# Performance work log

Measured on AMD Instinct MI355X. Metric: run time of the kernel, lower is better.

Reference implementation:

```python
"""Hybrid diffusion / flow-matching trunk: DEPTH layers, context-prefix serving step.

Every layer uses the same weights for context and latent tokens:
  adaLN: (shift1, scale1, gate1, shift2, scale2, gate2) = SiLU(cond) @ w_ada[l] + b_ada[l]
         (cond = c_ctx for context tokens, c for latent tokens).
  sub-layer 1: RMSNorm -> modulate -> one combined input projection whose columns feed
    A  chunked spatial-gating MLP (8 groups x 128 ch, 128-position chunks, bidirectional),
    B  softmax attention, 8 heads x 128: latent queries use a 2-D neighbourhood window
       (min(8,ROWS) x 16, clamped, over the GRID_W=64 grid) with a learned 2-D relative
       bias and 2-D axial rotary, plus ALL context keys in one softmax; context queries
       attend to all context keys (no position),
    C  bidirectional HGRN2 (8 heads, key dim 128, value dim 128), chunkwise scans; latent
       scans start from the cached final context state of the same direction,
    and three per-channel sigmoid branch gates. Each branch is lifted to D_MODEL, gated,
    summed and sent through one output projection; post-RMSNorm; gated residual.
  sub-layer 2: RMSNorm -> modulate -> SwiGLU FFN -> post-RMSNorm -> gated residual.

Inputs: x_prompt (BATCH, SEQ, D), x_sample (DEC_BATCH, DEC_SEQ, D),
  cache_attn_k, cache_attn_v (DEC_BATCH, DEPTH, PAST_LEN, 8, 128),
  state_hgrn (DEC_BATCH, DEPTH, 2, 8, 128, 128)  [axis 2: forward, backward],
  c (DEC_BATCH, D), c_ctx (D,), then the weights.
Returns (y_prompt, y_sample, new_attn_k, new_attn_v, new_state_hgrn):
  y_prompt (BATCH, SEQ, D), y_sample (DEC_BATCH, DEC_SEQ, D),
  new_attn_k, new_attn_v (BATCH, DEPTH, SEQ, 8, 128),
  new_state_hgrn (BATCH, DEPTH, 2, 8, 128, 128).
"""
import jax, jax.numpy as jnp
from jax import lax

D_MODEL = 2048
BATCH = 32
SEQ = 256
DEPTH = 4
DEC_BATCH = 2
DEC_SEQ = 1024
PAST_LEN = 512

GRID_W = 64
A_GROUPS = 8
A_GROUP_DIM = 128
A_WIDTH = A_GROUPS * A_GROUP_DIM
A_CHUNK = 128
B_HEADS = 8
B_HEAD_DIM = 128
B_WIDTH = B_HEADS * B_HEAD_DIM
NB_ROWS_MAX = 8
NB_COLS = 16
ROPE_THETA = 10000.0
CTX_Q_BLOCK = 128
C_HEADS = 8
C_KEY_DIM = 128
C_VAL_DIM = 128
C_FWIDTH = C_HEADS * C_KEY_DIM
C_VWIDTH = C_HEADS * C_VAL_DIM
C_CHUNK = 32
D_FF = -(-8 * D_MODEL // (3 * 256)) * 256
NORM_EPS = 1e-6
NEG_INF = -1e30
IN_SIZES = (A_WIDTH, A_WIDTH, B_WIDTH, B_WIDTH, B_WIDTH, C_FWIDTH, C_FWIDTH, C_FWIDTH,
            C_VWIDTH, C_VWIDTH, D_MODEL, D_MODEL, D_MODEL)
IN_WIDTH = sum(IN_SIZES)


def rmsnorm(x, g=None):
    xf = x.astype(jnp.float32)
    y = xf * lax.rsqrt(jnp.mean(xf * xf, -1, keepdims=True) + NORM_EPS)
    if g is not None:
        y = y * g.astype(jnp.float32)
    return y.astype(x.dtype)


def layernorm_plain(x):
    xf = x.astype(jnp.float32)
    mu = jnp.mean(xf, -1, keepdims=True)
    var = jnp.mean(jnp.square(xf - mu), -1, keepdims=True)
    return ((xf - mu) * lax.rsqrt(var + NORM_EPS)).astype(x.dtype)


def split_cols(z):
    out, start = [], 0
    for size in IN_SIZES:
        out.append(z[..., start:start + size])
        start += size
    return out


def ada_mod(cond, w_ada_l, b_ada_l):
    m = jax.nn.silu(cond) @ w_ada_l + b_ada_l
    return jnp.split(m[:, None, :], 6, axis=-1)


def axial_rope(x):
    n, hd = x.shape[1], x.shape[-1]
    ax = hd // 2
    pos = jnp.arange(n)
    inv = ROPE_THETA ** (-jnp.arange(0, ax, 2, dtype=jnp.float32) / ax)

    def rot(xa, p):
        ang = p.astype(jnp.float32)[:, None] * inv[None, :]
        ang = jnp.concatenate([ang, ang], -1)[None, :, None, :]
        x1, x2 = jnp.split(xa, 2, axis=-1)
        return xa * jnp.cos(ang) + jnp.concatenate([-x2, x1], -1) * jnp.sin(ang)

    xf = x.astype(jnp.float32)
    out = jnp.concatenate([rot(xf[..., :ax], pos // GRID_W), rot(xf[..., ax:], pos % GRID_W)], -1)
    return out.astype(x.dtype)


def chunk_mlp(u, v, w_s, b_s):
    bsz, n, _ = u.shape
    u = jax.nn.gelu(u)
    v = layernorm_plain(jax.nn.gelu(v))
    vr = v.reshape(bsz, n // A_CHUNK, A_CHUNK, A_GROUPS, A_GROUP_DIM)
    z = jnp.einsum('gts,bnsgc->bntgc', w_s, vr) + b_s.T[:, :, None]
    return u * z.reshape(bsz, n, A_WIDTH)


def ctx_attention(q, k, v):
    bsz, n, h, hd = q.shape
    scale = hd ** -0.5
    qb = q.reshape(bsz, n // CTX_Q_BLOCK, CTX_Q_BLOCK, h, hd).swapaxes(0, 1)

    def block(q_blk):
        s = jnp.einsum('bqhd,blhd->bhql', q_blk, k).astype(jnp.float32) * scale
        p = jax.nn.softmax(s, axis=-1).astype(v.dtype)
        return jnp.einsum('bhql,blhd->bqhd', p, v)

    return lax.map(block, qb).swapaxes(0, 1).reshape(bsz, n, h, hd)


def nbhd_attention(q, k, v, k_ctx, v_ctx, rpb):
    bsz, n, h, hd = q.shape
    rows = n // GRID_W
    wr = min(NB_ROWS_MAX, rows)
    scale = hd ** -0.5
    grid = lambda t: t.reshape(bsz, rows, GRID_W, h, hd)
    qg, kg, vg = grid(q), grid(k), grid(v)
    cols = jnp.arange(GRID_W)
    c_start = jnp.clip(cols - NB_COLS // 2, 0, GRID_W - NB_COLS)
    col_ok = (cols[None, :] >= c_start[:, None]) & (cols[None, :] < c_start[:, None] + NB_COLS)
    dc_idx = jnp.clip(cols[None, :] - cols[:, None] + NB_COLS - 1, 0, 2 * NB_COLS - 2)
    rpb_cols = rpb[:, :, dc_idx]
    n_loc = wr * GRID_W

    def row_block(r):
        r_start = jnp.clip(r - wr // 2, 0, rows - wr)
        q_r = lax.dynamic_index_in_dim(qg, r, axis=1, keepdims=False)
        k_r = lax.dynamic_slice_in_dim(kg, r_start, wr, axis=1)
        v_r = lax.dynamic_slice_in_dim(vg, r_start, wr, axis=1)
        dr_idx = r_start + jnp.arange(wr) - r + NB_ROWS_MAX - 1
        bias = jnp.take(rpb_cols, dr_idx, axis=1).transpose(0, 2, 1, 3).astype(jnp.float32)
        s_loc = jnp.einsum('bqhd,bjkhd->bhqjk', q_r, k_r).astype(jnp.float32) * scale + bias[None]
        s_loc = jnp.where(col_ok[:, None, :], s_loc, NEG_INF)
        s_ctx = jnp.einsum('bqhd,blhd->bhql', q_r, k_ctx).astype(jnp.float32) * scale
        s = jnp.concatenate([s_loc.reshape(bsz, h, GRID_W, n_loc), s_ctx], -1)
        p = jax.nn.softmax(s, axis=-1).astype(v.dtype)
        p_loc = p[..., :n_loc].reshape(bsz, h, GRID_W, wr, GRID_W)
        return (jnp.einsum('bhqjk,bjkhd->bqhd', p_loc, v_r)
                + jnp.einsum('bhql,blhd->bqhd', p[..., n_loc:], v_ctx))

    o = lax.map(row_block, jnp.arange(rows))
    return o.swapaxes(0, 1).reshape(bsz, n, h, hd)


def hgrn_lower_bounds(lb_logits):
    p = jax.nn.softmax(lb_logits.astype(jnp.float32), axis=1)
    cs = jnp.cumsum(p, axis=1)
    return cs - cs[:, :1]


def hgrn_gates(z, lb):
    zf = z.astype(jnp.float32)
    log_f = jnp.logaddexp(jnp.log(lb), jnp.log1p(-lb) + jax.nn.log_sigmoid(zf))
    k = (1.0 - lb) * jax.nn.sigmoid(-zf)
    return log_f, k


def hgrn_scan(q, k, v, log_f, s0):
    bsz, n, h, _ = q.shape
    dv = v.shape[-1]
    nch = n // C_CHUNK

    def chunks(t):
        return t.astype(jnp.float32).reshape(bsz, nch, C_CHUNK, h, t.shape[-1]).swapaxes(0, 1)

    causal = jnp.tril(jnp.ones((C_CHUNK, C_CHUNK), dtype=bool))[None, :, :, None, None]

    def step(state, xs):
        qc, kc, vc, lf = xs
        b = jnp.cumsum(lf, axis=1)
        o_inter = jnp.einsum('bthd,bhde->bthe', qc * jnp.exp(b), state)
        decay = jnp.exp(jnp.where(causal, b[:, :, None] - b[:, None, :], -jnp.inf))
        attn = jnp.einsum('bthd,bshd,btshd->bhts', qc, kc, decay)
        o_intra = jnp.einsum('bhts,bshe->bthe', attn, vc)
        b_last = b[:, -1]
        state = (jnp.exp(b_last)[..., None] * state
                 + jnp.einsum('bshd,bshe->bhde', kc * jnp.exp(b_last[:, None] - b), vc))
        return state, o_inter + o_intra

    s_fin, o = lax.scan(step, s0.astype(jnp.float32), (chunks(q), chunks(k), chunks(v), chunks(log_f)))
    return o.swapaxes(0, 1).reshape(bsz, n, h, dv), s_fin


def hgrn_bidir(q, k_f, k_b, log_f_f, log_f_b, v, s0_f, s0_b):
    o_f, s_f = hgrn_scan(q, k_f, v, log_f_f, s0_f)
    rev = lambda t: jnp.flip(t, axis=1)
    o_b, s_b = hgrn_scan(rev(q), rev(k_b), rev(v), rev(log_f_b), s0_b)
    return o_f + rev(o_b), s_f, s_b


def swiglu(h, w_i, w_o):
    up, gate = jnp.split(h @ w_i, 2, axis=-1)
    return (jax.nn.silu(gate) * up) @ w_o


def trunk_layer(x, cond, p, lb, l, ctx):
    bsz, n, _ = x.shape
    sh1, sc1, g1, sh2, sc2, g2 = ada_mod(cond, p['w_ada'][l], p['b_ada'][l])
    gains = p['norm_g'][l]
    h = rmsnorm(x, gains[0]) * (1.0 + sc1) + sh1
    (a_u, a_v, b_q, b_k, b_v, c_q, c_ff, c_fb, c_i, c_g,
     gt_a, gt_b, gt_c) = split_cols(h @ p['w_in'][l])
    y_a = chunk_mlp(a_u, a_v, p['a_w'][l], p['a_b'][l])
    heads = lambda t: t.reshape(bsz, n, B_HEADS, B_HEAD_DIM)
    q, k, v = heads(b_q), heads(b_k), heads(b_v)
    if ctx is None:
        o_b = ctx_attention(q, k, v)
        s0_f = jnp.zeros((bsz, C_HEADS, C_KEY_DIM, C_VAL_DIM), jnp.float32)
        s0_b = s0_f
    else:
        k_ctx, v_ctx, s0_f, s0_b = ctx
        o_b = nbhd_attention(axial_rope(q), axial_rope(k), v, k_ctx, v_ctx, p['rpb'][l])
    y_b = o_b.reshape(bsz, n, B_WIDTH)
    chead = lambda t, d: t.reshape(bsz, n, C_HEADS, d)
    log_f_f, k_f = hgrn_gates(c_ff, lb[0, l])
    log_f_b, k_b = hgrn_gates(c_fb, lb[1, l])
    o_c, s_f, s_b = hgrn_bidir(chead(jax.nn.silu(c_q), C_KEY_DIM), chead(k_f, C_KEY_DIM), chead(k_b, C_KEY_DIM),
                               chead(log_f_f, C_KEY_DIM), chead(log_f_b, C_KEY_DIM), chead(c_i, C_VAL_DIM),
                               s0_f, s0_b)
    y_c = rmsnorm(o_c).reshape(bsz, n, C_VWIDTH).astype(x.dtype) * jax.nn.silu(c_g)
    merged = (jax.nn.sigmoid(gt_a) * (y_a @ p['w_up_a'][l])
              + jax.nn.sigmoid(gt_b) * (y_b @ p['w_up_b'][l])
              + jax.nn.sigmoid(gt_c) * (y_c @ p['w_up_c'][l]))
    x = x + g1 * rmsnorm(merged @ p['w_out'][l], gains[1])
    h2 = rmsnorm(x, gains[2]) * (1.0 + sc2) + sh2
    x = x + g2 * rmsnorm(swiglu(h2, p['w_ffn_in'][l], p['w_ffn_out'][l]), gains[3])
    if ctx is None:
        return x, (k, v, jnp.stack([s_f, s_b], axis=1))
    return x, None


def setup_inputs(seed: int = 0) -> dict:
    key = jax.random.key(seed)
    ks = jax.random.split(key, 22)
    nrm = lambda kk, shape, s: jax.random.normal(kk, shape, jnp.float32) * s
    return {
        'x_prompt': nrm(ks[0], (BATCH, SEQ, D_MODEL), 1.0),
        'x_sample': nrm(ks[1], (DEC_BATCH, DEC_SEQ, D_MODEL), 1.0),
        'cache_attn_k': nrm(ks[2], (DEC_BATCH, DEPTH, PAST_LEN, B_HEADS, B_HEAD_DIM), 1.0),
        'cache_attn_v': nrm(ks[3], (DEC_BATCH, DEPTH, PAST_LEN, B_HEADS, B_HEAD_DIM), 1.0),
        'state_hgrn': nrm(ks[4], (DEC_BATCH, DEPTH, 2, C_HEADS, C_KEY_DIM, C_VAL_DIM), 0.3),
        'c': nrm(ks[5], (DEC_BATCH, D_MODEL), 1.0),
        'c_ctx': nrm(ks[6], (D_MODEL,), 1.0),
        'w_ada': nrm(ks[7], (DEPTH, D_MODEL, 6 * D_MODEL), 0.5 * D_MODEL ** -0.5),
        'b_ada': nrm(ks[8], (DEPTH, 6 * D_MODEL), 0.02),
        'norm_g': 1.0 + nrm(ks[9], (DEPTH, 4, D_MODEL), 0.02),
        'w_in': nrm(ks[10], (DEPTH, D_MODEL, IN_WIDTH), D_MODEL ** -0.5),
        'a_spatial_w': nrm(ks[11], (DEPTH, A_GROUPS, A_CHUNK, A_CHUNK), A_CHUNK ** -0.5),
        'a_spatial_b': 1.0 + nrm(ks[12], (DEPTH, A_GROUPS, A_CHUNK), 0.1),
        'nb_rpb': nrm(ks[13], (DEPTH, B_HEADS, 2 * NB_ROWS_MAX - 1, 2 * NB_COLS - 1), 0.5),
        'hgrn_lb_logits': nrm(ks[14], (2, DEPTH, C_FWIDTH), 0.5),
        'w_up_a': nrm(ks[15], (DEPTH, A_WIDTH, D_MODEL), A_WIDTH ** -0.5),
        'w_up_b': nrm(ks[16], (DEPTH, B_WIDTH, D_MODEL), B_WIDTH ** -0.5),
        'w_up_c': nrm(ks[17], (DEPTH, C_VWIDTH, D_MODEL), C_VWIDTH ** -0.5),
        'w_out': nrm(ks[18], (DEPTH, D_MODEL, D_MODEL), D_MODEL ** -0.5),
        'w_ffn_in': nrm(ks[19], (DEPTH, D_MODEL, 2 * D_FF), D_MODEL ** -0.5),
        'w_ffn_out': nrm(ks[20], (DEPTH, D_FF, D_MODEL), D_FF ** -0.5),
    }


def reference(x_prompt, x_sample, cache_attn_k, cache_attn_v, state_hgrn, c, c_ctx,
              w_ada, b_ada, norm_g, w_in, a_spatial_w, a_spatial_b, nb_rpb, hgrn_lb_logits,
              w_up_a, w_up_b, w_up_c, w_out, w_ffn_in, w_ffn_out):
    p = {'w_ada': w_ada, 'b_ada': b_ada, 'norm_g': norm_g, 'w_in': w_in,
         'a_w': a_spatial_w, 'a_b': a_spatial_b, 'rpb': nb_rpb,
         'w_up_a': w_up_a, 'w_up_b': w_up_b, 'w_up_c': w_up_c, 'w_out': w_out,
         'w_ffn_in': w_ffn_in, 'w_ffn_out': w_ffn_out}
    lb = hgrn_lower_bounds(hgrn_lb_logits)

    y_prompt = x_prompt
    ks_, vs_, ss_ = [], [], []
    for l in range(DEPTH):
        y_prompt, (k_l, v_l, s_l) = trunk_layer(y_prompt, c_ctx[None, :], p, lb, l, None)
        ks_.append(k_l)
        vs_.append(v_l)
        ss_.append(s_l)
    new_attn_k = jnp.stack(ks_, axis=1)
    new_attn_v = jnp.stack(vs_, axis=1)
    new_state_hgrn = jnp.stack(ss_, axis=1)

    y_sample = x_sample
    for l in range(DEPTH):
        ctx = (cache_attn_k[:, l], cache_attn_v[:, l], state_hgrn[:, l, 0], state_hgrn[:, l, 1])
        y_sample, _ = trunk_layer(y_sample, c, p, lb, l, ctx)

    return (y_prompt, y_sample, new_attn_k, new_attn_v, new_state_hgrn)
```

## Files before the change

kernel.hip:

```cpp
#include <hip/hip_runtime.h>
#include <cstdio>
#include <cstdint>
namespace pg8 {
#define PG8_LAS __attribute__((address_space(3)))
typedef unsigned short bf16_t;
typedef short bf16x8 __attribute__((ext_vector_type(8)));
typedef float f32x4 __attribute__((ext_vector_type(4)));
typedef unsigned u32x4 __attribute__((ext_vector_type(4)));
constexpr int BM = 256, BK = 64, HALF = 128, HTB = HALF * BK * 2  , STAGE_BYTES = 8 * HTB, NXCD = 8, WGM = 8;

__host__ __device__ __forceinline__ int lds_byte(int r, int c) { const int st = (r >> 4) * 2 + (c >> 5), rr = r & 15, cc = c & 31, ob = rr * 64 + cc * 2; return st * 1024 + (ob ^ (((ob >> 9) & 1) << 5)); }
__host__ __device__ __forceinline__ void stage_rc(int b, int& R, int& C) { const int st = b / 1024, sb = b % 1024, swz = sb ^ (((sb >> 9) & 1) << 5); R = (st >> 1) * 16 + swz / 64; C = (st & 1) * 32 + (swz % 64) / 2; }
__host__ __device__ __forceinline__ int perm32(int rho) { const int n = rho >> 4, i = rho & 15; return 8 * (i >> 2) + 4 * n + (i & 3); }

struct Unit { int pm, pn, kq; };
struct SplitOrder {
    int G, c;
    __host__ __device__ void init(int G_, int c_) { G = G_; c = c_; }
    __host__ __device__ bool next(int i, Unit& u) const { const long L = (long)i * G + c; if (L >= 256) return false; const int t = (int)L >> 2; u.kq = (int)L & 3; u.pm = t & 7; u.pn = t >> 3; return true; }
    __device__ __forceinline__ void a_ready(const Unit&) const {}
    __device__ __forceinline__ void done(const Unit&) const {}
};
struct Gemm { const bf16_t* A; const bf16_t* Bt; int M, N, K, lda, ldb, koff; };

struct StaticOrder {
    int nM, nN, nwg, G, c;
    __host__ __device__ void init(int M, int N, int G_, int c_) { nM = M / BM; nN = N / BM; nwg = nM * nN; G = G_; c = c_; }
    __host__ __device__ bool next(int i, Unit& u) const {
        const long L = (long)i * G + c; if (L >= nwg) return false;
        int wgid = (int)L; { const int q = nwg / NXCD, r = nwg % NXCD, xcd = wgid % NXCD, off = wgid / NXCD; wgid = (xcd < r ? xcd * (q + 1) : r * (q + 1) + (xcd - r) * q) + off; }
        const int nig = WGM * nN, gid = wgid / nig, fm = gid * WGM, gsz = (nM - fm) < WGM ? (nM - fm) : WGM;
        u.pm = fm + ((wgid % nig) % gsz); u.pn = (wgid % nig) / gsz; u.kq = 0; return true;
    }
    __device__ __forceinline__ void a_ready(const Unit&) const {}
    __device__ __forceinline__ void done(const Unit&) const {}
};
template <class Epi, class Sched, bool ALIGN_EPI = false, bool SP2 = false>
__device__ __forceinline__ void gemm_phase(PG8_LAS unsigned char* lds, const Gemm g, const Sched& S, const Epi& E) {
    int tid_ = threadIdx.x; asm volatile("" : "+v"(tid_));
    const int tid = tid_, wid = __builtin_amdgcn_readfirstlane(tid >> 6), lane = tid & 63, wr = wid >> 2, wc = wid & 3, fr = lane & 15, fq = lane >> 4;
    const int K = g.K, nt = K / BK;
    unsigned voffA[2], voffB[2];
#pragma unroll
    for (int i = 0; i < 2; ++i) { int R, C; stage_rc(tid * 16 + i * 8192, R, C); const int Rb = Epi::PERM ? ((R & ~31) + perm32(R & 31)) : R;
        voffA[i] = (unsigned)(R * g.lda + C) * 2u; voffB[i] = (unsigned)(Rb * g.ldb + C) * 2u; }
    const size_t kstep = (size_t)(BK * 2);
    const size_t hstepA = (size_t)HALF * g.lda * 2, hstepB = (size_t)HALF * g.ldb * 2;
    const size_t tstepA = 2 * hstepA, tstepB = 2 * hstepB;
    const unsigned ldsw = (unsigned)wid * 1024u;
    const int aoff = lds_byte(wr * 64 + fr, fq * 8), boff = lds_byte(wc * 32 + fr, fq * 8);
#define PG8_SA(b, h) (((b) * 2 + (h)) * HTB)
#define PG8_SB(b, h) ((4 + (b) * 2 + (h)) * HTB)
#define PG8_STAGE(bufoff, gbase, voff) do { _Pragma("unroll") for (int _i = 0; _i < 2; ++_i) \
        __builtin_amdgcn_global_load_lds((const unsigned*)((const char*)(gbase) + (voff)[_i]), (PG8_LAS unsigned*)(lds + (bufoff) + ldsw + _i * 8192), 16, 0, 0); } while (0)
#define PG8_LDA(dst, b, h) do { _Pragma("unroll") for (int m = 0; m < 4; ++m) _Pragma("unroll") for (int k = 0; k < 2; ++k) dst[m][k] = *(const PG8_LAS bf16x8*)(lds + PG8_SA(b, h) + aoff + m * 2048 + k * 1024); } while (0)
#define PG8_LDB(dst, b, h) do { _Pragma("unroll") for (int n = 0; n < 2; ++n) _Pragma("unroll") for (int k = 0; k < 2; ++k) dst[n][k] = *(const PG8_LAS bf16x8*)(lds + PG8_SB(b, h) + boff + n * 2048 + k * 1024); } while (0)
#define PG8_MMA(ai, bj, At, Bt) do { __builtin_amdgcn_s_setprio(1); _Pragma("unroll") for (int m = 0; m < 4; ++m) _Pragma("unroll") for (int n = 0; n < 2; ++n) _Pragma("unroll") for (int k = 0; k < 2; ++k) \
        acc[ai][bj][m][n] = __builtin_amdgcn_mfma_f32_16x16x32_bf16(Bt[n][k], At[m][k], acc[ai][bj][m][n], 0, 0, 0); __builtin_amdgcn_s_setprio(0); } while (0)
#define PG8_WAIT_V(n) asm volatile("s_waitcnt vmcnt(" #n ")" ::: "memory")
#define PG8_WAIT_L(n) asm volatile("s_waitcnt lgkmcnt(" #n ")" ::: "memory")
#define PG8_BAR __builtin_amdgcn_s_barrier()
#define PG8_SCHED __builtin_amdgcn_sched_barrier(0)
    Unit cur, nxt; int ui = 0;
    if (!S.next(0, cur)) return;
    f32x4 acc[2][2][4][2];
#pragma unroll
    for (int a = 0; a < 2; ++a)
#pragma unroll
        for (int b = 0; b < 2; ++b)
#pragma unroll
            for (int m = 0; m < 4; ++m)
#pragma unroll
                for (int n = 0; n < 2; ++n) acc[a][b][m][n] = (f32x4){0.f, 0.f, 0.f, 0.f};
    bf16x8 At[4][2], B0[2][2], B1[2][2];
    const char* cA = (const char*)g.A + (size_t)cur.pm * tstepA + (size_t)cur.kq * g.koff; const char* cB = (const char*)g.Bt + (size_t)cur.pn * tstepB + (size_t)cur.kq * g.koff;
    S.a_ready(cur);
    if constexpr (SP2) {
        PG8_STAGE(PG8_SB(0, 0), cB, voffB); PG8_STAGE(PG8_SB(0, 1), cB + hstepB, voffB); PG8_STAGE(PG8_SA(0, 0), cA, voffA); PG8_STAGE(PG8_SA(0, 1), cA + hstepA, voffA);
        if (wr == 1) PG8_BAR;
        PG8_WAIT_V(2); PG8_BAR;
        PG8_STAGE(PG8_SB(1, 0), cB + kstep, voffB); PG8_STAGE(PG8_SA(1, 0), cA + kstep, voffA); PG8_STAGE(PG8_SB(1, 1), cB + hstepB + kstep, voffB);
        PG8_WAIT_V(6); PG8_BAR;
    } else {
        PG8_STAGE(PG8_SB(0, 0), cB, voffB); PG8_STAGE(PG8_SA(0, 0), cA, voffA); PG8_STAGE(PG8_SB(0, 1), cB + hstepB, voffB); PG8_STAGE(PG8_SA(0, 1), cA + hstepA, voffA);
        if (wr == 1) PG8_BAR;
        PG8_WAIT_V(4); PG8_BAR;
        PG8_STAGE(PG8_SB(1, 0), cB + kstep, voffB); PG8_STAGE(PG8_SA(1, 0), cA + kstep, voffA); PG8_STAGE(PG8_SB(1, 1), cB + hstepB + kstep, voffB);
        PG8_WAIT_V(6); PG8_BAR;
    }
    for (;;) {
        const bool has_next = S.next(ui + 1, nxt);
        const char* nA = has_next ? (const char*)g.A + (size_t)nxt.pm * tstepA + (size_t)nxt.kq * g.koff : cA; const char* nB = has_next ? (const char*)g.Bt + (size_t)nxt.pn * tstepB + (size_t)nxt.kq * g.koff : cB;
        for (int t = 0; t < nt; t += 2) {
            const bool last = (t == nt - 2);
            const char* a1 = cA + (size_t)(t + 1) * kstep;
            const char* a2 = last ? nA : cA + (size_t)(t + 2) * kstep; const char* b2 = last ? nB : cB + (size_t)(t + 2) * kstep;
            const char* a3 = a2 + kstep; const char* b3 = b2 + kstep;
            if (last && has_next) S.a_ready(nxt);
            if constexpr (Epi::HOOK) { if (t == Epi::H1 || t == Epi::H2) E.hook(acc, cur, t, wr, wc, fr, fq); }
            if constexpr (SP2) {
            PG8_LDB(B0, 0, 0); PG8_LDB(B1, 0, 1); PG8_SCHED; PG8_LDA(At, 0, 0); PG8_STAGE(PG8_SA(1, 1), a1 + hstepA, voffA);
            PG8_WAIT_V(8); PG8_WAIT_L(0); PG8_BAR; PG8_MMA(0, 0, At, B0); PG8_MMA(0, 1, At, B1); PG8_BAR; PG8_SCHED;
            PG8_LDA(At, 0, 1); PG8_STAGE(PG8_SB(0, 0), b2, voffB); PG8_STAGE(PG8_SB(0, 1), b2 + hstepB, voffB); PG8_STAGE(PG8_SA(0, 0), a2, voffA);
            PG8_WAIT_V(8); PG8_WAIT_L(0); PG8_BAR; PG8_MMA(1, 0, At, B0); PG8_MMA(1, 1, At, B1); PG8_BAR; PG8_SCHED;
            PG8_LDB(B0, 1, 0); PG8_LDB(B1, 1, 1); PG8_SCHED; PG8_LDA(At, 1, 0); PG8_STAGE(PG8_SA(0, 1), a2 + hstepA, voffA);
            PG8_WAIT_V(8); PG8_WAIT_L(0); PG8_BAR; PG8_MMA(0, 0, At, B0); PG8_MMA(0, 1, At, B1); PG8_BAR; PG8_SCHED;
            PG8_LDA(At, 1, 1); PG8_STAGE(PG8_SB(1, 0), b3, voffB); PG8_STAGE(PG8_SB(1, 1), b3 + hstepB, voffB); PG8_STAGE(PG8_SA(1, 0), a3, voffA);
            PG8_WAIT_V(8); PG8_WAIT_L(0); PG8_BAR; PG8_MMA(1, 0, At, B0); PG8_MMA(1, 1, At, B1); PG8_BAR; PG8_SCHED;
            } else {
            PG8_LDB(B0, 0, 0); PG8_SCHED; PG8_LDA(At, 0, 0); PG8_STAGE(PG8_SA(1, 1), a1 + hstepA, voffA);
            PG8_WAIT_L(8); PG8_BAR; PG8_WAIT_L(0); PG8_MMA(0, 0, At, B0); PG8_BAR; PG8_SCHED;
            PG8_LDB(B1, 0, 1); PG8_STAGE(PG8_SB(0, 0), b2, voffB);
            PG8_BAR; PG8_WAIT_L(0); PG8_MMA(0, 1, At, B1); PG8_BAR;
            PG8_LDA(At, 0, 1); PG8_STAGE(PG8_SA(0, 0), a2, voffA);
            PG8_BAR; PG8_WAIT_L(0); PG8_MMA(1, 0, At, B0); PG8_BAR; PG8_SCHED;
            PG8_STAGE(PG8_SB(0, 1), b2 + hstepB, voffB);
            PG8_WAIT_V(6); PG8_BAR; PG8_MMA(1, 1, At, B1); PG8_BAR;
            PG8_LDB(B0, 1, 0); PG8_SCHED; PG8_LDA(At, 1, 0); PG8_STAGE(PG8_SA(0, 1), a2 + hstepA, voffA);
            PG8_WAIT_L(8); PG8_BAR; PG8_WAIT_L(0); PG8_MMA(0, 0, At, B0); PG8_BAR; PG8_SCHED;
            PG8_LDB(B1, 1, 1); PG8_STAGE(PG8_SB(1, 0), b3, voffB);
            PG8_BAR; PG8_WAIT_L(0); PG8_MMA(0, 1, At, B1); PG8_BAR;
            PG8_LDA(At, 1, 1); PG8_STAGE(PG8_SA(1, 0), a3, voffA);
            PG8_BAR; PG8_WAIT_L(0); PG8_MMA(1, 0, At, B0); PG8_BAR; PG8_SCHED;
            PG8_STAGE(PG8_SB(1, 1), b3 + hstepB, voffB);
            PG8_WAIT_V(6); PG8_BAR; PG8_MMA(1, 1, At, B1); PG8_BAR;
            }
        }
        if constexpr (ALIGN_EPI) { if (wr == 0) PG8_BAR; }
        if constexpr (!Epi::AFTER_DRAIN) { E(acc, cur, wr, wc, fr, fq); S.done(cur); }
        if (!has_next) break;
#pragma unroll
        for (int a = 0; a < 2; ++a)
#pragma unroll
            for (int b = 0; b < 2; ++b)
#pragma unroll
                for (int m = 0; m < 4; ++m)
#pragma unroll
                    for (int n = 0; n < 2; ++n) acc[a][b][m][n] = (f32x4){0.f, 0.f, 0.f, 0.f};
        cur = nxt; cA = nA; cB = nB; ++ui;
        if constexpr (ALIGN_EPI) { if (wr == 1) PG8_BAR; }
    }
    PG8_WAIT_V(0);
    if constexpr (!ALIGN_EPI) { if (wr == 0) PG8_BAR; }
    PG8_BAR;
    if constexpr (Epi::AFTER_DRAIN) { E.fused(acc, cur, wr, wc, fr, fq, lds, wid, lane); S.done(cur); }
#undef PG8_SA
#undef PG8_SB
#undef PG8_STAGE
#undef PG8_LDA
#undef PG8_LDB
#undef PG8_MMA
#undef PG8_WAIT_V
#undef PG8_WAIT_L
#undef PG8_BAR
#undef PG8_SCHED
}
}

#define GAS __attribute__((address_space(1)))
#define LAS __attribute__((address_space(3)))
typedef unsigned short bf16;
typedef unsigned v4u __attribute__((ext_vector_type(4)));
typedef unsigned v2u __attribute__((ext_vector_type(2)));
typedef float f32x4 __attribute__((ext_vector_type(4)));

constexpr int DM = 2048, NCTX = 8192, NLAT = 2048, MTOK = 10240, DEPTH = 4;
constexpr int INW = 16384, DFF = 5632, NFI = 11264, YW = 3072;
constexpr float EPS = 1e-6f;
constexpr int NWAVES = 8, NTHR = 512;

constexpr size_t MiB = 1u << 20;
constexpr size_t WS_CTL = 0, CTL_ZERO_BYTES = 1 * MiB;
constexpr size_t WS_MOD = 1 * MiB;
constexpr size_t WS_LB = 2 * MiB;
constexpr size_t WS_ROPE = 2 * MiB + 65536;
constexpr size_t WS_WT = 4 * MiB;
constexpr size_t WL_ELEMS = 78643200;
constexpr size_t OFF_IN = 0, OFF_UP = 33554432, OFF_OUT = 39845888, OFF_FI = 44040192, OFF_FO = 67108864;
constexpr size_t WS_Z = 604 * MiB;
constexpr size_t WS_LOGF = 924 * MiB;
constexpr size_t WS_H = 1004 * MiB;
constexpr size_t WS_Y = 1044 * MiB;
constexpr size_t WS_OF = 1104 * MiB;
constexpr size_t WS_OB = 1144 * MiB;
constexpr size_t WS_TP = 1184 * MiB;
constexpr size_t TPQ = 2048 * 2048;
constexpr size_t WS_MG = 1264 * MiB;
constexpr size_t WS_T = 1304 * MiB;
constexpr size_t WS_ACT = 1384 * MiB;
constexpr size_t WS_END = 1494 * MiB;
constexpr int CW_BAR = 4096;
constexpr int CW_Q = 16384;
constexpr size_t OUT_Y = 0, OUT_K = 20971520, OUT_V = OUT_K + 33554432, OUT_S = OUT_V + 33554432, OUT_END = OUT_S + 33554432;

constexpr int LDS_BYTES = 155648;
constexpr int LDSCTL_OFF = 154624;

constexpr int PH_PRO = 0, PH_T1 = 1, PH_L0 = 2, PH_PER_LAYER = 9, PH_END = PH_L0 + DEPTH * PH_PER_LAYER;

struct Args {
    const float *x_prompt, *x_sample, *cache_k, *cache_v, *state, *c, *c_ctx, *w_ada, *b_ada, *norm_g, *w_in, *a_w, *a_b, *rpb, *lb_logits, *w_up_a, *w_up_b, *w_up_c, *w_out, *w_fi, *w_fo;
    float* out; unsigned char* ws; int ph_lo, ph_hi;
};

__device__ __forceinline__ float bf2f_lo(unsigned w) { return __uint_as_float(w << 16); }
__device__ __forceinline__ float bf2f_hi(unsigned w) { return __uint_as_float(w & 0xffff0000u); }
__device__ __forceinline__ unsigned f2bf(float f) { unsigned u = __float_as_uint(f); return (u + 0x7fffu + ((u >> 16) & 1u)) >> 16; }
__device__ __forceinline__ unsigned pk2(float lo, float hi) { return f2bf(lo) | (f2bf(hi) << 16); }
__device__ __forceinline__ void unpack8(const v4u w, float (&f)[8]) {
    f[0] = bf2f_lo(w.x); f[1] = bf2f_hi(w.x); f[2] = bf2f_lo(w.y); f[3] = bf2f_hi(w.y); f[4] = bf2f_lo(w.z); f[5] = bf2f_hi(w.z); f[6] = bf2f_lo(w.w); f[7] = bf2f_hi(w.w); }
__device__ __forceinline__ v4u pack8(const float (&f)[8]) { v4u w; w.x = pk2(f[0], f[1]); w.y = pk2(f[2], f[3]); w.z = pk2(f[4], f[5]); w.w = pk2(f[6], f[7]); return w; }
__device__ __forceinline__ float wave_sum(float v) {
#pragma unroll
    for (int o = 1; o < 64; o <<= 1) v += __shfl_xor(v, o);
    return v;
}
__device__ __forceinline__ float sigmoidf_(float x) { return 1.0f / (1.0f + __expf(-x)); }
__device__ __forceinline__ float siluf_(float x) { return x / (1.0f + __expf(-x)); }
__device__ __forceinline__ float gelu_tanh_(float x) { const float y = 1.5957691216057308f * (x + 0.044715f * x * x * x); return x / (1.0f + __expf(-y)); }

#define XB_TMO      128
#define XB_XCNT(j)  (256  + 64 * (j))
#define XB_XSUB(j)  (1280 + 64 * (j))
#define XB_XGEN(j)  (2304 + 64 * (j))
#define XB_TOP      3328
#define XB_TOPGEN   3392
#define XCD_BAR_WORDS 3456
#define XB_SPIN_CAP (1u << 18)
__device__ __forceinline__ unsigned xb_ld(unsigned* p)              { return __hip_atomic_load(p, __ATOMIC_RELAXED, __HIP_MEMORY_SCOPE_AGENT); }
__device__ __forceinline__ unsigned xb_add(unsigned* p, unsigned v) { return __hip_atomic_fetch_add(p, v, __ATOMIC_RELAXED, __HIP_MEMORY_SCOPE_AGENT); }
__device__ __forceinline__ unsigned xb_xcc_id() { return (unsigned)__builtin_amdgcn_s_getreg((3 << 11) | 20) & 0xFu; }
#define XB_SPIN(cond, bar) do { unsigned _sp = 0; while (cond) { __builtin_amdgcn_s_sleep(1); \
    if ((++_sp & 255u) == 0u) { if (xb_ld(&(bar)[XB_TMO])) break; if (_sp > XB_SPIN_CAP) { atomicAdd(&(bar)[XB_TMO], 1u); break; } } } } while (0)
struct XcdBarrier { unsigned* bar; unsigned x; volatile LAS unsigned* st; };
__device__ __forceinline__ XcdBarrier xcd_barrier_post(unsigned* bar, volatile LAS unsigned* st) {
    XcdBarrier b; b.bar = bar; b.x = xb_xcc_id(); b.st = st;
    if (threadIdx.x == 0) (void)xb_add(&bar[XB_XCNT(b.x)], 1u);
    return b;
}
__device__ __forceinline__ void xcd_barrier_complete(unsigned* bar, unsigned x, unsigned& nloc, unsigned& nx) {
    const unsigned G = gridDim.x * gridDim.y * gridDim.z;
    unsigned sum, cnt, mine, sp = 0u;
    for (;;) {
        sum = 0u; cnt = 0u; mine = 0u;
#pragma unroll
        for (unsigned j = 0; j < 16; ++j) { const unsigned c = xb_ld(&bar[XB_XCNT(j)]); sum += c; cnt += (c > 0u) ? 1u : 0u; mine = (j == x) ? c : mine; }
        if (sum == G) break;
        __builtin_amdgcn_s_sleep(1);
        if ((++sp & 255u) == 0u) { if (xb_ld(&bar[XB_TMO])) break; if (sp > XB_SPIN_CAP) { atomicAdd(&bar[XB_TMO], 1u); break; } }
    }
    nloc = mine > 0u ? mine : 1u; nx = cnt > 0u ? cnt : 1u;
}
__device__ __forceinline__ void xcd_barrier(const XcdBarrier& b) {
    asm volatile("s_waitcnt vmcnt(0)" ::: "memory");
    __syncthreads();
    if (threadIdx.x == 0) {
        unsigned* bar = b.bar;
        __builtin_amdgcn_s_waitcnt(0);
        unsigned nloc = b.st[0], nx = b.st[1];
        if (nloc == 0u) { xcd_barrier_complete(bar, b.x, nloc, nx); b.st[0] = nloc; b.st[1] = nx; }
        const unsigned old = xb_add(&bar[XB_XSUB(b.x)], 1u);
        const unsigned gen = old / nloc;
        if (old + 1u == (gen + 1u) * nloc) {
            __builtin_amdgcn_fence(__ATOMIC_RELEASE, "agent");
            asm volatile("s_waitcnt vmcnt(0)" ::: "memory");
            const unsigned og = xb_add(&bar[XB_TOP], 1u);
            const unsigned tg = og / nx;
            if (og + 1u == (tg + 1u) * nx) xb_add(&bar[XB_TOPGEN], 1u);
            else XB_SPIN(xb_ld(&bar[XB_TOPGEN]) == tg, bar);
            __builtin_amdgcn_fence(__ATOMIC_ACQUIRE, "agent");
            xb_add(&bar[XB_XGEN(b.x)], 1u);
            asm volatile("s_waitcnt vmcnt(0)" ::: "memory");
        } else {
            XB_SPIN(xb_ld(&bar[XB_XGEN(b.x)]) == gen, bar);
            __builtin_amdgcn_fence(__ATOMIC_ACQUIRE, "agent");
            asm volatile("s_waitcnt vmcnt(0)" ::: "memory");
        }
    }
    __syncthreads();
}

struct EpiIn {
    static constexpr bool PERM = true, AFTER_DRAIN = false, HOOK = false; static constexpr int H1 = -1, H2 = -1;
    bf16* Z; float* LOGF; const float* lbp  ; float* outK; float* outV;
    __device__ __forceinline__ void operator()(const f32x4 (&acc)[2][2][4][2], const pg8::Unit& u, int wr, int wc, int fr, int fq) const {
        const int seg = u.pn >> 2;
        const int row0 = u.pm * 256 + wr * 64 + fr, colt = u.pn * 256 + wc * 32 + 8 * fq;
#pragma unroll
        for (int ai = 0; ai < 2; ++ai)
#pragma unroll
            for (int m = 0; m < 4; ++m) {
                const int row = row0 + ai * 128 + m * 16;
#pragma unroll
                for (int bj = 0; bj < 2; ++bj) {
                    const int col = colt + bj * 128;
                    float v[8];
#pragma unroll
                    for (int j = 0; j < 4; ++j) { v[j] = acc[ai][bj][m][0][j]; v[4 + j] = acc[ai][bj][m][1][j]; }
                    if (seg == 6 || seg == 7) {
                        const float* lb = lbp + (seg - 6) * 4096 + (col - (seg == 6 ? 6144 : 7168));
                        float o[8];
#pragma unroll
                        for (int j = 0; j < 8; ++j) { const float b = lb[j]; o[j] = logf(b + (1.0f - b) * sigmoidf_(v[j])); }
                        float* dst = LOGF + (size_t)row * 2048 + (col - 6144);
                        *(f32x4*)dst = (f32x4){o[0], o[1], o[2], o[3]}; *(f32x4*)(dst + 4) = (f32x4){o[4], o[5], o[6], o[7]};
                    } else {
                        if (seg == 3 || seg == 4) {
                            if (row < NCTX) { float* dst = (seg == 3 ? outK : outV) + ((size_t)(row >> 8) * 1024 + (row & 255)) * 1024 + (col - (seg == 3 ? 3072 : 4096));
                                *(f32x4*)dst = (f32x4){v[0], v[1], v[2], v[3]}; *(f32x4*)(dst + 4) = (f32x4){v[4], v[5], v[6], v[7]}; }
                        } else if (seg == 0 || seg == 1) {
#pragma unroll
                            for (int j = 0; j < 8; ++j) v[j] = gelu_tanh_(v[j]);
                        } else if (seg == 5 || seg == 9) {
#pragma unroll
                            for (int j = 0; j < 8; ++j) v[j] = siluf_(v[j]);
                        } else if (seg >= 10) {
#pragma unroll
                            for (int j = 0; j < 8; ++j) v[j] = sigmoidf_(v[j]);
                        }
                        *(v4u*)(Z + (size_t)row * INW + col) = pack8(v);
                    }
                }
                asm volatile("" ::: "memory");
            }
    }
};
struct EpiUpK {
    static constexpr bool PERM = true, AFTER_DRAIN = false, HOOK = true; static constexpr int H1 = 16, H2 = 32;
    const bf16* Zg  ; bf16* MG;
    __device__ __forceinline__ void hook(f32x4 (&acc)[2][2][4][2], const pg8::Unit& u, int t, int wr, int wc, int fr, int fq) const {
        int frl = fr, fql = fq; asm volatile("" : "+v"(frl), "+v"(fql));
        const int row0 = u.pm * 256 + wr * 64 + frl, colt = u.pn * 256 + wc * 32 + 8 * fql;
        const bf16* zn = Zg + (t == 16 ? 0 : 2048);
#pragma unroll
        for (int ai = 0; ai < 2; ++ai)
#pragma unroll
            for (int m = 0; m < 4; ++m) {
                const size_t ro = (size_t)(row0 + ai * 128 + m * 16) * INW + colt;
#pragma unroll
                for (int bj = 0; bj < 2; ++bj) {
                    const v4u nw = *(const v4u*)(zn + ro + bj * 128), dw = *(const v4u*)(zn + 2048 + ro + bj * 128);
                    float gn[8], gd[8]; unpack8(nw, gn); unpack8(dw, gd);
#pragma unroll
                    for (int j = 0; j < 4; ++j) { acc[ai][bj][m][0][j] *= gn[j] * __builtin_amdgcn_rcpf(gd[j]); acc[ai][bj][m][1][j] *= gn[4 + j] * __builtin_amdgcn_rcpf(gd[4 + j]); }
                    asm volatile("" ::: "memory");
                }
            }
    }
    __device__ __forceinline__ void operator()(const f32x4 (&acc)[2][2][4][2], const pg8::Unit& u, int wr, int wc, int fr, int fq) const {
        const int row0 = u.pm * 256 + wr * 64 + fr, colt = u.pn * 256 + wc * 32 + 8 * fq;
#pragma unroll
        for (int ai = 0; ai < 2; ++ai)
#pragma unroll
            for (int m = 0; m < 4; ++m) {
                const int row = row0 + ai * 128 + m * 16;
#pragma unroll
                for (int bj = 0; bj < 2; ++bj) {
                    const int col = colt + bj * 128;
                    float g[8]; unpack8(*(const v4u*)(Zg + 4096 + (size_t)row * INW + col), g);
                    float v[8];
#pragma unroll
                    for (int j = 0; j < 4; ++j) { v[j] = acc[ai][bj][m][0][j] * g[j]; v[4 + j] = acc[ai][bj][m][1][j] * g[4 + j]; }
                    *(v4u*)(MG + (size_t)row * DM + col) = pack8(v);
                }
                asm volatile("" ::: "memory");
            }
    }
};
struct EpiF32P {
    static constexpr bool PERM = true, AFTER_DRAIN = false, HOOK = false; static constexpr int H1 = -1, H2 = -1;
    float* C; int ldc; size_t kq_stride;
    __device__ __forceinline__ void operator()(const f32x4 (&acc)[2][2][4][2], const pg8::Unit& u, int wr, int wc, int fr, int fq) const {
        const int row0 = u.pm * 256 + wr * 64 + fr, colt = u.pn * 256 + wc * 32 + 8 * fq;
#pragma unroll
        for (int ai = 0; ai < 2; ++ai)
#pragma unroll
            for (int m = 0; m < 4; ++m) {
                float* rp = C + (size_t)u.kq * kq_stride + (size_t)(row0 + ai * 128 + m * 16) * ldc + colt;
#pragma unroll
                for (int bj = 0; bj < 2; ++bj) { *(f32x4*)(rp + bj * 128) = acc[ai][bj][m][0]; *(f32x4*)(rp + bj * 128 + 4) = acc[ai][bj][m][1]; }
            }
    }
};
struct EpiSwi {
    static constexpr bool PERM = true, AFTER_DRAIN = false, HOOK = false; static constexpr int H1 = -1, H2 = -1;
    bf16* ACT;
    __device__ __forceinline__ void operator()(const f32x4 (&acc)[2][2][4][2], const pg8::Unit& u, int wr, int wc, int fr, int fq) const {
        const int row0 = u.pm * 256 + wr * 64 + fr, colt = u.pn * 128 + wc * 32 + 8 * fq;
#pragma unroll
        for (int ai = 0; ai < 2; ++ai)
#pragma unroll
            for (int m = 0; m < 4; ++m) {
                float v[8];
#pragma unroll
                for (int j = 0; j < 4; ++j) { v[j] = siluf_(acc[ai][1][m][0][j]) * acc[ai][0][m][0][j]; v[4 + j] = siluf_(acc[ai][1][m][1][j]) * acc[ai][0][m][1][j]; }
                *(v4u*)(ACT + (size_t)(row0 + ai * 128 + m * 16) * DFF + colt) = pack8(v);
            }
    }
};

struct Ctx {
    LAS unsigned char* lds; int tid, lane, wave, vcu, G;
};

__device__ __forceinline__ void cvt_item(const float* W, int N, int k0, int n0, bf16* dst, int dld, int drow0, int dcol0, LAS float* scr, int lane) {
    const float* src = W + (size_t)(k0 + (lane >> 4)) * N + n0 + 4 * (lane & 15);
    f32x4 v[16];
#pragma unroll
    for (int i = 0; i < 16; ++i) v[i] = *(const f32x4*)(src + (size_t)(4 * i) * N);
#pragma unroll
    for (int i = 0; i < 16; ++i) { LAS float* s = scr + (4 * i + (lane >> 4)) * 65 + 4 * (lane & 15); s[0] = v[i].x; s[1] = v[i].y; s[2] = v[i].z; s[3] = v[i].w; }
    asm volatile("s_waitcnt lgkmcnt(0)" ::: "memory");
    const int c = lane & 7;
#pragma unroll
    for (int j = 0; j < 8; ++j) { const int n = (lane >> 3) + 8 * j; const LAS float* s = scr + (8 * c) * 65 + n;
        v4u o; o.x = pk2(s[0 * 65], s[1 * 65]); o.y = pk2(s[2 * 65], s[3 * 65]); o.z = pk2(s[4 * 65], s[5 * 65]); o.w = pk2(s[6 * 65], s[7 * 65]);
        *(v4u*)(dst + (size_t)(drow0 + n) * dld + dcol0 + 8 * c) = o; }
    asm volatile("s_waitcnt lgkmcnt(0)" ::: "memory");
}
__device__ __forceinline__ void phase_prologue(const Args& a, const Ctx& F) {
    unsigned char* ws = a.ws;
    bf16* WT = (bf16*)(ws + WS_WT);
    {
        LAS float* scr = (LAS float*)(F.lds + F.wave * 16640);
        const int gw = F.vcu * NWAVES + F.wave, NGW = F.G * NWAVES;
        constexpr int IT_IN = 32 * 256, IT_UP = 16 * 32, IT_OUT = 32 * 32, IT_FI = 32 * 176, IT_FO = 88 * 32, IT_LAYER = IT_IN + 3 * IT_UP + IT_OUT + IT_FI + IT_FO;
        for (int it = gw; it < DEPTH * IT_LAYER; it += NGW) {
            const int l = it / IT_LAYER; int r = it % IT_LAYER;
            bf16* wl = WT + (size_t)l * WL_ELEMS;
            if (r < IT_IN) { const int kb = r / 256, nb = r % 256; cvt_item(a.w_in + (size_t)l * DM * INW, INW, 64 * kb, 64 * nb, wl + OFF_IN, DM, 64 * nb, 64 * kb, scr, F.lane); continue; }
            r -= IT_IN;
            if (r < 3 * IT_UP) { const int br = r / IT_UP, q = r % IT_UP, kb = q / 32, nb = q % 32;
                const float* w = (br == 0 ? a.w_up_a : (br == 1 ? a.w_up_b : a.w_up_c)) + (size_t)l * 1024 * DM;
                cvt_item(w, DM, 64 * kb, 64 * nb, wl + OFF_UP, YW, 64 * nb, 1024 * br + 64 * kb, scr, F.lane); continue; }
            r -= 3 * IT_UP;
            if (r < IT_OUT) { const int kb = r / 32, nb = r % 32; cvt_item(a.w_out + (size_t)l * DM * DM, DM, 64 * kb, 64 * nb, wl + OFF_OUT, DM, 64 * nb, 64 * kb, scr, F.lane); continue; }
            r -= IT_OUT;
            if (r < IT_FI) { const int kb = r / 176, nb = r % 176; const int n0 = 64 * nb;
                const int drow = (n0 < DFF) ? (256 * (n0 / 128) + (n0 % 128)) : (256 * ((n0 - DFF) / 128) + 128 + ((n0 - DFF) % 128));
                cvt_item(a.w_fi + (size_t)l * DM * NFI, NFI, 64 * kb, n0, wl + OFF_FI, DM, drow, 64 * kb, scr, F.lane); continue; }
            r -= IT_FI;
            { const int kb = r / 32, nb = r % 32; cvt_item(a.w_fo + (size_t)l * DFF * DM, DM, 64 * kb, 64 * nb, wl + OFF_FO, DFF, 64 * nb, 64 * kb, scr, F.lane); }
        }
    }
    __syncthreads();
    {
        LAS float* sc = (LAS float*)F.lds;
        LAS float* red = (LAS float*)(F.lds + 24576);
        float* MOD = (float*)(ws + WS_MOD);
        for (int i = F.tid; i < 3 * DM; i += NTHR) { const int ci = i / DM, k = i % DM; const float x = (ci == 0) ? a.c_ctx[k] : a.c[(ci - 1) * DM + k]; sc[i] = x / (1.0f + expf(-x)); }
        __syncthreads();
        const int cx = F.tid & 31, kg = F.tid >> 5;
        for (int u = F.vcu; u < 4 * 96; u += F.G) {
            const int l = u / 96, cb = u % 96;
            const float* wp = a.w_ada + ((size_t)l * DM + 128 * kg) * 12288 + 128 * cb + 4 * cx;
            f32x4 a0 = {0.f, 0.f, 0.f, 0.f}, a1 = a0, a2 = a0;
#pragma unroll 8
            for (int k = 0; k < 128; ++k) { const f32x4 w = *(const f32x4*)(wp + (size_t)k * 12288);
                const float s0 = sc[128 * kg + k], s1 = sc[DM + 128 * kg + k], s2 = sc[2 * DM + 128 * kg + k];
                a0 += w * s0; a1 += w * s1; a2 += w * s2; }
#pragma unroll
            for (int j = 0; j < 4; ++j) { red[(kg * 3 + 0) * 128 + 4 * cx + j] = a0[j]; red[(kg * 3 + 1) * 128 + 4 * cx + j] = a1[j]; red[(kg * 3 + 2) * 128 + 4 * cx + j] = a2[j]; }
            __syncthreads();
            if (F.tid < 384) { const int ci = F.tid / 128, col = F.tid % 128; float s = 0.f;
#pragma unroll
                for (int g = 0; g < 16; ++g) s += red[(g * 3 + ci) * 128 + col];
                MOD[(size_t)(l * 3 + ci) * 12288 + 128 * cb + col] = s + a.b_ada[l * 12288 + 128 * cb + col]; }
            __syncthreads();
        }
    }
    {
        float* LB = (float*)(ws + WS_LB); float* ROPE = (float*)(ws + WS_ROPE);
        for (int i = F.vcu * NTHR + F.tid; i < 2048; i += F.G * NTHR) {
            const int dir = i / 1024, f = i % 1024;
            float x[4], mx = -3.0e38f;
#pragma unroll
            for (int l = 0; l < 4; ++l) { x[l] = a.lb_logits[(dir * 4 + l) * 1024 + f]; mx = fmaxf(mx, x[l]); }
            float e[4], s = 0.f;
#pragma unroll
            for (int l = 0; l < 4; ++l) { e[l] = expf(x[l] - mx); s += e[l]; }
            float cs = 0.f;
#pragma unroll
            for (int l = 0; l < 4; ++l) { if (l > 0) cs += e[l] / s; LB[(dir * 4 + l) * 1024 + f] = cs; }
            const int p = i / 32, fi = i % 32;
            const float inv = powf(10000.0f, -(float)(2 * fi) / 64.0f), ang = (float)p * inv;
            ROPE[2 * i] = cosf(ang); ROPE[2 * i + 1] = sinf(ang);
        }
    }
}

__device__ __forceinline__ void rownorm_phase(const Args& a, const Ctx& F, bool first, const float* T, const float* gate  , const float* gpost,
                                              bool write_h, const float* gn, const float* scv, const float* shv  ) {
    float* X = a.out + OUT_Y; bf16* H = (bf16*)(a.ws + WS_H); const float* TP = (const float*)(a.ws + WS_TP);
    const int gw = F.vcu * NWAVES + F.wave, NGW = F.G * NWAVES;
    for (int m = gw; m < MTOK; m += NGW) {
        const int ci = (m < NCTX) ? 0 : 1 + ((m - NCTX) >> 10);
        const float* xr = first ? ((m < NCTX) ? a.x_prompt + (size_t)m * DM : a.x_sample + (size_t)(m - NCTX) * DM) : X + (size_t)m * DM;
        f32x4 x[8];
#pragma unroll
        for (int j = 0; j < 8; ++j) x[j] = *((const f32x4*)xr + F.lane + 64 * j);
        if (T) {
            f32x4 t[8]; float ss = 0.f;
#pragma unroll
            for (int j = 0; j < 8; ++j) {
                if (m < NCTX) t[j] = *((const f32x4*)(T + (size_t)m * DM) + F.lane + 64 * j);
                else { const f32x4* tp = (const f32x4*)(TP + (size_t)(m - NCTX) * DM) + F.lane + 64 * j; t[j] = (tp[0] + tp[TPQ / 4]) + (tp[2 * (TPQ / 4)] + tp[3 * (TPQ / 4)]); }
                ss += (t[j].x * t[j].x + t[j].y * t[j].y) + (t[j].z * t[j].z + t[j].w * t[j].w); }
            const float r = 1.0f / sqrtf(wave_sum(ss) * (1.0f / DM) + EPS);
#pragma unroll
            for (int j = 0; j < 8; ++j) { const f32x4 gp = *((const f32x4*)gpost + F.lane + 64 * j), gt = *((const f32x4*)(gate + (size_t)ci * 12288) + F.lane + 64 * j);
                x[j] += gt * (t[j] * r * gp); }
        }
        if (T || first) {
#pragma unroll
            for (int j = 0; j < 8; ++j) *((f32x4*)(X + (size_t)m * DM) + F.lane + 64 * j) = x[j];
        }
        if (write_h) {
            float ss = 0.f;
#pragma unroll
            for (int j = 0; j < 8; ++j) ss += (x[j].x * x[j].x + x[j].y * x[j].y) + (x[j].z * x[j].z + x[j].w * x[j].w);
            const float r = 1.0f / sqrtf(wave_sum(ss) * (1.0f / DM) + EPS);
#pragma unroll
            for (int j = 0; j < 8; ++j) { const f32x4 g = *((const f32x4*)gn + F.lane + 64 * j), s = *((const f32x4*)(scv + (size_t)ci * 12288) + F.lane + 64 * j), b = *((const f32x4*)(shv + (size_t)ci * 12288) + F.lane + 64 * j);
                const f32x4 h = x[j] * r * g * (s + 1.0f) + b;
                v2u w; w.x = pk2(h.x, h.y); w.y = pk2(h.z, h.w);
                *((v2u*)(H + (size_t)m * DM) + F.lane + 64 * j) = w; }
        }
    }
}

__device__ __forceinline__ void phase_ycnorm(const Args& a, const Ctx& F) {
    const float* OFp = (const float*)(a.ws + WS_OF); const float* OBp = (const float*)(a.ws + WS_OB);
    const bf16* Z = (const bf16*)(a.ws + WS_Z); bf16* Y = (bf16*)(a.ws + WS_Y);
    const int gw = F.vcu * NWAVES + F.wave, NGW = F.G * NWAVES;
    for (int m = gw; m < MTOK; m += NGW) {
        float o[16]; float ss = 0.f;
#pragma unroll
        for (int j = 0; j < 4; ++j) { const f32x4 p = *((const f32x4*)(OFp + (size_t)m * 1024 + 16 * F.lane) + j), q = *((const f32x4*)(OBp + (size_t)m * 1024 + 16 * F.lane) + j);
            const f32x4 s = p + q; o[4 * j] = s.x; o[4 * j + 1] = s.y; o[4 * j + 2] = s.z; o[4 * j + 3] = s.w; ss += (s.x * s.x + s.y * s.y) + (s.z * s.z + s.w * s.w); }
        ss += __shfl_xor(ss, 1); ss += __shfl_xor(ss, 2); ss += __shfl_xor(ss, 4);
        const float r = 1.0f / sqrtf(ss * (1.0f / 128.0f) + EPS);
        float g0[8], g1[8];
        unpack8(*(const v4u*)(Z + (size_t)m * INW + 9216 + 16 * F.lane), g0); unpack8(*(const v4u*)(Z + (size_t)m * INW + 9216 + 16 * F.lane + 8), g1);
        float y0[8], y1[8];
#pragma unroll
        for (int j = 0; j < 8; ++j) { y0[j] = o[j] * r * g0[j]; y1[j] = o[8 + j] * r * g1[j]; }
        *(v4u*)(Y + (size_t)m * YW + 2048 + 16 * F.lane) = pack8(y0); *(v4u*)(Y + (size_t)m * YW + 2048 + 16 * F.lane + 8) = pack8(y1);
    }
}

typedef short bf16x8 __attribute__((ext_vector_type(8)));
typedef short s16x4 __attribute__((ext_vector_type(4)));
typedef float f32x16 __attribute__((ext_vector_type(16)));
typedef __bf16 bf16x2_t __attribute__((ext_vector_type(2)));
typedef __bf16 bf16x4_t __attribute__((ext_vector_type(4)));
typedef float f32x2_t __attribute__((ext_vector_type(2)));
#define MFMA32(a, b, c) __builtin_amdgcn_mfma_f32_32x32x16_bf16((a), (b), (c), 0, 0, 0)
__device__ __forceinline__ unsigned cvtpk(float lo, float hi) { const f32x2_t v = {lo, hi}; return __builtin_bit_cast(unsigned, __builtin_convertvector(v, bf16x2_t)); }
__device__ __forceinline__ bf16x8 pack_regs(const f32x16& x, int s) {
    v4u p; p.x = cvtpk(x[8 * s], x[8 * s + 1]); p.y = cvtpk(x[8 * s + 2], x[8 * s + 3]); p.z = cvtpk(x[8 * s + 4], x[8 * s + 5]); p.w = cvtpk(x[8 * s + 6], x[8 * s + 7]);
    return __builtin_bit_cast(bf16x8, p);
}
__device__ __forceinline__ s16x4 tr_read(const LAS unsigned char* p) { return __builtin_bit_cast(s16x4, __builtin_amdgcn_ds_read_tr16_b64_v4bf16((LAS bf16x4_t*)p)); }
__device__ __forceinline__ bf16x8 tr_pair(const LAS unsigned char* lo, const LAS unsigned char* hi) { const s16x4 a = tr_read(lo), b = tr_read(hi); return __builtin_shufflevector(a, b, 0, 1, 2, 3, 4, 5, 6, 7); }
constexpr float ATT_SCALE = 0.08838834764831845f;
constexpr int KP = 272, VP = 320;
constexpr int ATT_K_OFF = 0, ATT_V_OFF = 256 * KP, ATT_RPB_OFF = ATT_V_OFF + 256 * VP;
struct AttnW { f32x16 O[4]; float m, l; };
template <int MODE, bool QLDS>
__device__ __forceinline__ void attn_tile(AttnW& W, const bf16x8 (&qf)[8], const LAS unsigned char* Ql, const LAS unsigned char* Kl, const LAS unsigned char* Vl, int kt0, int lane, const LAS float* rpb_row, int kc0, int qc) {
    const int r = lane & 31, h = lane >> 5;
    f32x16 sacc;
#pragma unroll
    for (int i = 0; i < 16; ++i) sacc[i] = 0.f;
    const LAS unsigned char* kp = Kl + (kt0 + r) * KP + 16 * h;
#pragma unroll
    for (int ks = 0; ks < 8; ++ks) { const bf16x8 a = *(const LAS bf16x8*)(kp + 32 * ks); const bf16x8 q = QLDS ? *(const LAS bf16x8*)(Ql + 32 * ks) : qf[ks]; sacc = MFMA32(a, q, sacc); }
    float mt = -1.0e30f;
    if (MODE == 1) {
        const int c_start = min(max(qc - 8, 0), 48);
        const int kb = kc0 + 4 * h - c_start;
        const LAS float* bp = rpb_row + (kc0 + 4 * h - qc + 15);
#pragma unroll
        for (int i = 0; i < 16; ++i) { const int off = (i & 3) + 8 * (i >> 2); const bool ok = (unsigned)(kb + off) < 16u;
            const float bias = bp[ok ? off : (qc - kc0 - 4 * h)];
            const float v = ok ? (sacc[i] * ATT_SCALE + bias) : -1.0e30f; sacc[i] = v; mt = fmaxf(mt, v); }
    } else {
#pragma unroll
        for (int i = 0; i < 16; ++i) { sacc[i] *= ATT_SCALE; mt = fmaxf(mt, sacc[i]); }
    }
    mt = fmaxf(mt, __shfl_xor(mt, 32));
    const float mn = fmaxf(W.m, mt), alpha = __expf(W.m - mn);
    float ls = 0.f;
#pragma unroll
    for (int i = 0; i < 16; ++i) { const float e = (MODE == 1 && sacc[i] < -1.0e29f) ? 0.f : __expf(sacc[i] - mn); sacc[i] = e; ls += e; }
    ls += __shfl_xor(ls, 32);
    W.l = W.l * alpha + ls; W.m = mn;
    if (__any(alpha != 1.0f)) {
#pragma unroll
        for (int dt = 0; dt < 4; ++dt)
#pragma unroll
            for (int i = 0; i < 16; ++i) W.O[dt][i] *= alpha;
    }
    const bf16x8 pb0 = pack_regs(sacc, 0), pb1 = pack_regs(sacc, 1);
    const int g = (lane >> 4) & 1, q4 = (lane & 15) >> 2, p4 = lane & 3;
    const LAS unsigned char* vp = Vl + (kt0 + 4 * h + q4) * VP + 32 * g + 8 * p4;
#pragma unroll
    for (int dt = 0; dt < 4; ++dt) {
        const bf16x8 v0 = tr_pair(vp + 64 * dt, vp + 64 * dt + 8 * VP);
        const bf16x8 v1 = tr_pair(vp + 64 * dt + 16 * VP, vp + 64 * dt + 24 * VP);
        W.O[dt] = MFMA32(v0, pb0, W.O[dt]); W.O[dt] = MFMA32(v1, pb1, W.O[dt]);
    }
}
__device__ __forceinline__ void attn_init(AttnW& W) {
    W.m = -1.0e30f; W.l = 0.f;
#pragma unroll
    for (int dt = 0; dt < 4; ++dt)
#pragma unroll
        for (int i = 0; i < 16; ++i) W.O[dt][i] = 0.f;
}
__device__ __forceinline__ void attn_store_dt(const f32x16& O, float inv, bf16* yrow, int dt, int h) {
#pragma unroll
    for (int g4 = 0; g4 < 4; ++g4) { v2u w; w.x = cvtpk(O[4 * g4] * inv, O[4 * g4 + 1] * inv); w.y = cvtpk(O[4 * g4 + 2] * inv, O[4 * g4 + 3] * inv);
        *(v2u*)(yrow + 32 * dt + 8 * g4 + 4 * h) = w; }
}

__device__ __forceinline__ void unitAttnCtx(const Args& a, const Ctx& F, int unit) {
    const int hd = unit & 7, b = unit >> 3;
    const bf16* Z = (const bf16*)(a.ws + WS_Z); bf16* Y = (bf16*)(a.ws + WS_Y);
    const LAS unsigned char* Kl = F.lds + ATT_K_OFF; const LAS unsigned char* Vl = F.lds + ATT_V_OFF;
    for (int p = F.tid; p < 4096; p += NTHR) { const int key = p >> 4, c16 = p & 15; const bf16* src = Z + (size_t)(b * 256 + key) * INW + hd * 128 + 8 * c16;
        *(LAS v4u*)(F.lds + ATT_K_OFF + key * KP + 16 * c16) = *(const v4u*)(src + 3072); *(LAS v4u*)(F.lds + ATT_V_OFF + key * VP + 16 * c16) = *(const v4u*)(src + 4096); }
    AttnW W; attn_init(W); bf16x8 qf[8];
    const int r = F.lane & 31, h = F.lane >> 5;
    const int mq = b * 256 + 32 * F.wave + r;
    { const bf16* qp = Z + (size_t)mq * INW + 2048 + hd * 128 + 8 * h;
#pragma unroll
      for (int ks = 0; ks < 8; ++ks) qf[ks] = __builtin_bit_cast(bf16x8, *(const v4u*)(qp + 16 * ks)); }
    __syncthreads();
#pragma unroll 1
    for (int kt = 0; kt < 8; ++kt) attn_tile<0, false>(W, qf, nullptr, Kl, Vl, 32 * kt, F.lane, nullptr, 0, 0);
    const float inv = 1.0f / W.l;
    bf16* yrow = Y + (size_t)mq * YW + 1024 + hd * 128;
#pragma unroll
    for (int dt = 0; dt < 4; ++dt) attn_store_dt(W.O[dt], inv, yrow, dt, h);
    __syncthreads();
}
constexpr int LQ_OFF = 0, LK_OFF = 64 * KP, LV_OFF = LK_OFF + 128 * KP, LRPB_OFF = LV_OFF + 128 * VP;
__device__ __forceinline__ void unitAttnLat(const Args& a, const Ctx& F, int l, int unit) {
    const int gr = unit & 15, hd = (unit >> 4) & 7, b = unit >> 7;
    const bf16* Z = (const bf16*)(a.ws + WS_Z); bf16* Y = (bf16*)(a.ws + WS_Y);
    const float* ROPE = (const float*)(a.ws + WS_ROPE);
    const LAS unsigned char* Kl = F.lds + LK_OFF; const LAS unsigned char* Vl = F.lds + LV_OFF; LAS float* rp = (LAS float*)(F.lds + LRPB_OFF);
    const int r = F.lane & 31, h = F.lane >> 5, qh = F.wave & 1, kt = F.wave >> 1;
    const int qc = 32 * qh + r;
    const int r_start = min(max(gr - 4, 0), 8);
    const int mq = NCTX + b * 1024 + gr * 64 + qc;
    __syncthreads();
    for (int i = F.tid; i < 15 * 31; i += NTHR) rp[i] = a.rpb[(size_t)(l * 8 + hd) * 465 + i];
    {
        const int qq = F.tid >> 3, half = (F.tid >> 2) & 1, sp = F.tid & 3, pos = half ? qq : gr;
        const bf16* src = Z + (size_t)(NCTX + b * 1024 + gr * 64 + qq) * INW + 2048 + hd * 128 + 64 * half + 8 * sp;
        const float* rt = ROPE + 2 * (pos * 32 + 8 * sp);
        float x[8], y[8], lo[8], hi[8]; unpack8(*(const v4u*)src, x); unpack8(*(const v4u*)(src + 32), y);
#pragma unroll
        for (int j4 = 0; j4 < 4; ++j4) { const f32x4 cssn = *(const f32x4*)(rt + 4 * j4);
            lo[2 * j4] = x[2 * j4] * cssn.x - y[2 * j4] * cssn.y; hi[2 * j4] = y[2 * j4] * cssn.x + x[2 * j4] * cssn.y;
            lo[2 * j4 + 1] = x[2 * j4 + 1] * cssn.z - y[2 * j4 + 1] * cssn.w; hi[2 * j4 + 1] = y[2 * j4 + 1] * cssn.z + x[2 * j4 + 1] * cssn.w; }
        LAS unsigned char* d = F.lds + LQ_OFF + qq * KP + 2 * (64 * half + 8 * sp);
        *(LAS v4u*)d = pack8(lo); *(LAS v4u*)(d + 64) = pack8(hi);
    }
    AttnW W; attn_init(W);
    const LAS unsigned char* Ql = F.lds + LQ_OFF + qc * KP + 16 * h;
    const bf16x8 qdummy[8] = {};
#pragma unroll 1
    for (int chn = 0; chn < 8; ++chn) {
        __syncthreads();
        if (chn < 4) {
#pragma unroll 1
            for (int job = F.tid; job < 1024; job += NTHR) {
                const int key = job >> 3, half = (job >> 2) & 1, sp = job & 3;
                const int kr = r_start + 2 * chn + (key >> 6), kc = key & 63, pos = half ? kc : kr;
                const bf16* src = Z + (size_t)(NCTX + b * 1024 + kr * 64 + kc) * INW + 3072 + hd * 128 + 64 * half + 8 * sp;
                const float* rt = ROPE + 2 * (pos * 32 + 8 * sp);
                float x[8], y[8], lo[8], hi[8]; unpack8(*(const v4u*)src, x); unpack8(*(const v4u*)(src + 32), y);
#pragma unroll
                for (int j4 = 0; j4 < 4; ++j4) { const f32x4 cssn = *(const f32x4*)(rt + 4 * j4);
                    lo[2 * j4] = x[2 * j4] * cssn.x - y[2 * j4] * cssn.y; hi[2 * j4] = y[2 * j4] * cssn.x + x[2 * j4] * cssn.y;
                    lo[2 * j4 + 1] = x[2 * j4 + 1] * cssn.z - y[2 * j4 + 1] * cssn.w; hi[2 * j4 + 1] = y[2 * j4 + 1] * cssn.z + x[2 * j4 + 1] * cssn.w; }
                LAS unsigned char* d = F.lds + LK_OFF + key * KP + 2 * (64 * half + 8 * sp);
                *(LAS v4u*)d = pack8(lo); *(LAS v4u*)(d + 64) = pack8(hi);
            }
#pragma unroll 2
            for (int p = F.tid; p < 2048; p += NTHR) { const int key = p >> 4, c16 = p & 15; const int kr = r_start + 2 * chn + (key >> 6), kc = key & 63;
                *(LAS v4u*)(F.lds + LV_OFF + key * VP + 16 * c16) = *(const v4u*)(Z + (size_t)(NCTX + b * 1024 + kr * 64 + kc) * INW + 4096 + hd * 128 + 8 * c16); }
        } else {
#pragma unroll 2
            for (int p = F.tid; p < 2048; p += NTHR) { const int key = p >> 4, c16 = p & 15;
                const size_t off = ((size_t)(b * 4 + l) * 512 + 128 * (chn - 4) + key) * 1024 + hd * 128 + 8 * c16;
                const f32x4 k0 = *(const f32x4*)(a.cache_k + off), k1 = *(const f32x4*)(a.cache_k + off + 4), v0 = *(const f32x4*)(a.cache_v + off), v1 = *(const f32x4*)(a.cache_v + off + 4);
                v4u kw, vw; kw.x = cvtpk(k0.x, k0.y); kw.y = cvtpk(k0.z, k0.w); kw.z = cvtpk(k1.x, k1.y); kw.w = cvtpk(k1.z, k1.w);
                vw.x = cvtpk(v0.x, v0.y); vw.y = cvtpk(v0.z, v0.w); vw.z = cvtpk(v1.x, v1.y); vw.w = cvtpk(v1.z, v1.w);
                *(LAS v4u*)(F.lds + LK_OFF + key * KP + 16 * c16) = kw; *(LAS v4u*)(F.lds + LV_OFF + key * VP + 16 * c16) = vw; }
        }
        __syncthreads();
        if (chn < 4) {
            const int kr = r_start + 2 * chn + (kt >> 1), dr = kr - gr + 7;
            attn_tile<1, true>(W, qdummy, Ql, Kl, Vl, 32 * kt, F.lane, rp + dr * 31, 32 * (kt & 1), qc);
        } else {
            attn_tile<0, true>(W, qdummy, Ql, Kl, Vl, 32 * kt, F.lane, nullptr, 0, 0);
        }
    }
    __syncthreads();
    LAS float* ML = (LAS float*)F.lds; LAS float* OB = (LAS float*)(F.lds + 4096);
    ML[(F.wave * 2 + 0) * 64 + F.lane] = W.m; ML[(F.wave * 2 + 1) * 64 + F.lane] = W.l;
#pragma unroll
    for (int dt = 0; dt < 4; ++dt)
#pragma unroll
        for (int i = 0; i < 16; ++i) OB[(F.wave * 64 + dt * 16 + i) * 64 + F.lane] = W.O[dt][i];
    __syncthreads();
    {
        float mi[4], li[4], mt = -1.0e30f;
#pragma unroll
        for (int k = 0; k < 4; ++k) { const int w2 = 2 * k + qh; mi[k] = ML[(w2 * 2 + 0) * 64 + F.lane]; li[k] = ML[(w2 * 2 + 1) * 64 + F.lane]; mt = fmaxf(mt, mi[k]); }
        float wk[4], lt = 0.f;
#pragma unroll
        for (int k = 0; k < 4; ++k) { wk[k] = __expf(mi[k] - mt); lt += wk[k] * li[k]; }
        const float inv = 1.0f / lt;
#pragma unroll
        for (int k = 0; k < 4; ++k) wk[k] *= inv;
        bf16* yrow = Y + (size_t)mq * YW + 1024 + hd * 128 + 32 * kt + 4 * h;
#pragma unroll
        for (int g4 = 0; g4 < 4; ++g4) {
            float o[4];
#pragma unroll
            for (int i = 0; i < 4; ++i) { float sacc = 0.f;
#pragma unroll
                for (int k = 0; k < 4; ++k) sacc += wk[k] * OB[((2 * k + qh) * 64 + kt * 16 + 4 * g4 + i) * 64 + F.lane];
                o[i] = sacc; }
            v2u w; w.x = cvtpk(o[0], o[1]); w.y = cvtpk(o[2], o[3]);
            *(v2u*)(yrow + 8 * g4) = w;
            asm volatile("" ::: "memory");
        }
    }
    __syncthreads();
}

constexpr int AW_OFF = 0, AV_OFF = 128 * KP, AST_OFF = AV_OFF + 128 * VP;
__device__ __forceinline__ void unitA(const Args& a, const Ctx& F, int l, int unit) {
    const int ch = unit >> 3, g = unit & 7, m0 = ch * 128;
    const bf16* Z = (const bf16*)(a.ws + WS_Z); bf16* Y = (bf16*)(a.ws + WS_Y);
    LAS float* st = (LAS float*)(F.lds + AST_OFF);
    __syncthreads();
#pragma unroll 4
    for (int i = 0; i < 16; ++i) {
        const int s = 16 * F.wave + i;
        const bf16* rp = Z + (size_t)(m0 + s) * INW + 1024 + 16 * F.lane;
        float x0[8], x1[8]; unpack8(*(const v4u*)rp, x0); unpack8(*(const v4u*)(rp + 8), x1);
        float sm = 0.f, sq = 0.f;
#pragma unroll
        for (int j = 0; j < 8; ++j) { sm += x0[j] + x1[j]; sq += x0[j] * x0[j] + x1[j] * x1[j]; }
        sm = wave_sum(sm); sq = wave_sum(sq);
        const float mean = sm * (1.0f / 1024.0f), var = fmaxf(sq * (1.0f / 1024.0f) - mean * mean, 0.f);
        if (F.lane == 0) { st[s] = mean; st[128 + s] = 1.0f / sqrtf(var + EPS); }
    }
    {
        const int t = F.tid >> 2, s0 = 32 * (F.tid & 3);
        const float* wp = a.a_w + ((size_t)(l * 8 + g) * 128 + t) * 128 + s0;
#pragma unroll
        for (int q = 0; q < 4; ++q) { const f32x4 w0 = *(const f32x4*)(wp + 8 * q), w1 = *(const f32x4*)(wp + 8 * q + 4);
            v4u o; o.x = cvtpk(w0.x, w0.y); o.y = cvtpk(w0.z, w0.w); o.z = cvtpk(w1.x, w1.y); o.w = cvtpk(w1.z, w1.w);
            *(LAS v4u*)(F.lds + AW_OFF + t * KP + 2 * (s0 + 8 * q)) = o; }
    }
    __syncthreads();
    {
        const int s = F.tid >> 2, c0 = 32 * (F.tid & 3);
        const float mean = st[s], rstd = st[128 + s];
        const bf16* rp = Z + (size_t)(m0 + s) * INW + 1024 + 128 * g + c0;
#pragma unroll
        for (int q = 0; q < 4; ++q) { float x[8]; unpack8(*(const v4u*)(rp + 8 * q), x);
#pragma unroll
            for (int j = 0; j < 8; ++j) x[j] = (x[j] - mean) * rstd;
            *(LAS v4u*)(F.lds + AV_OFF + s * VP + 2 * (c0 + 8 * q)) = pack8(x); }
    }
    __syncthreads();
    const int lane = F.lane, r = lane & 31, h = lane >> 5, gq = (lane >> 4) & 1, q4 = (lane & 15) >> 2, p4 = lane & 3;
    const int ttile = F.wave & 3, ct0 = 2 * (F.wave >> 2);
    f32x16 acc[2];
#pragma unroll
    for (int c2 = 0; c2 < 2; ++c2)
#pragma unroll
        for (int i = 0; i < 16; ++i) acc[c2][i] = 0.f;
    {
        const LAS unsigned char* wp = F.lds + AW_OFF + (32 * ttile + r) * KP + 16 * h;
        const LAS unsigned char* vp = F.lds + AV_OFF + (8 * h + q4) * VP + 2 * (32 * ct0 + 16 * gq) + 8 * p4;
#pragma unroll
        for (int ks = 0; ks < 8; ++ks) {
            const bf16x8 wb = *(const LAS bf16x8*)(wp + 32 * ks);
#pragma unroll
            for (int c2 = 0; c2 < 2; ++c2) {
                const LAS unsigned char* v0 = vp + 16 * ks * VP + 64 * c2;
                acc[c2] = MFMA32(tr_pair(v0, v0 + 4 * VP), wb, acc[c2]);
            }
        }
    }
    {
        const int t = 32 * ttile + r; const float bsv = a.a_b[(l * 8 + g) * 128 + t];
        const bf16* up = Z + (size_t)(m0 + t) * INW + 128 * g + 4 * h; bf16* yp = Y + (size_t)(m0 + t) * YW + 128 * g + 4 * h;
#pragma unroll
        for (int c2 = 0; c2 < 2; ++c2)
#pragma unroll
            for (int g4 = 0; g4 < 4; ++g4) {
                const int c = 32 * (ct0 + c2) + 8 * g4;
                const v2u uw = *(const v2u*)(up + c);
                v2u o; o.x = cvtpk(bf2f_lo(uw.x) * (acc[c2][4 * g4] + bsv), bf2f_hi(uw.x) * (acc[c2][4 * g4 + 1] + bsv));
                o.y = cvtpk(bf2f_lo(uw.y) * (acc[c2][4 * g4 + 2] + bsv), bf2f_hi(uw.y) * (acc[c2][4 * g4 + 3] + bsv));
                *(v2u*)(yp + c) = o;
            }
    }
    __syncthreads();
}

constexpr int HG_QD = 0, HG_KD = 32 * KP, HG_KL = 2 * 32 * KP, HG_V = HG_KL + 32 * VP, HG_TOT = HG_V + 32 * VP, HG_G = HG_TOT + 2048, HG_DIR = HG_G + 512;
__device__ __forceinline__ void unitHgrn(const Args& a, const Ctx& F, int l, bool lat, int b, int hd) {
    const bf16* Z = (const bf16*)(a.ws + WS_Z); const float* LOGF = (const float*)(a.ws + WS_LOGF); bf16* Y = (bf16*)(a.ws + WS_Y);
    const int dir = F.wave >> 2, w4 = F.wave & 3, tl = F.tid & 255, lane = F.lane, r = lane & 31, h = lane >> 5;
    float* Og = (float*)(a.ws + (dir ? WS_OB : WS_OF));
    LAS unsigned char* base = F.lds + dir * HG_DIR;
    const int n = lat ? 1024 : 256, mbase = lat ? NCTX + b * 1024 : b * 256, nch = n >> 5;
    const int tt = tl >> 3, dc = tl & 7;
    const int ttw = lane >> 3;
    f32x16 S[4];
    if (lat) {
        const float* sp = a.state + ((((size_t)b * 4 + l) * 2 + dir) * 8 + hd) * 16384 + 32 * w4 + r;
#pragma unroll
        for (int dt = 0; dt < 4; ++dt)
#pragma unroll
            for (int i = 0; i < 16; ++i) S[dt][i] = sp[(size_t)(32 * dt + (i & 3) + 8 * (i >> 2) + 4 * h) * 128];
    } else {
#pragma unroll
        for (int dt = 0; dt < 4; ++dt)
#pragma unroll
            for (int i = 0; i < 16; ++i) S[dt][i] = 0.f;
    }
    v4u pq[2], pv[2]; f32x4 pf[4];
    {   const size_t m = (size_t)(mbase + (dir ? (n - 1 - tt) : tt));
        const bf16* zr = Z + m * INW + hd * 128 + 16 * dc; const float* fr = LOGF + m * 2048 + dir * 1024 + hd * 128 + 16 * dc;
        pq[0] = *(const v4u*)(zr + 5120); pq[1] = *(const v4u*)(zr + 5128); pv[0] = *(const v4u*)(zr + 8192); pv[1] = *(const v4u*)(zr + 8200);
#pragma unroll
        for (int j = 0; j < 4; ++j) pf[j] = *(const f32x4*)(fr + 4 * j); }
    __syncthreads();
#pragma unroll 1
    for (int c = 0; c < nch; ++c) {
        float bl[16], q[16];
        { float t0[8], t1[8]; unpack8(pq[0], t0); unpack8(pq[1], t1);
#pragma unroll
          for (int j = 0; j < 8; ++j) { q[j] = t0[j]; q[8 + j] = t1[j]; } }
#pragma unroll
        for (int j = 0; j < 16; ++j) bl[j] = pf[j >> 2][j & 3];
        const v4u vraw0 = pv[0], vraw1 = pv[1];
        float lf[16];
#pragma unroll
        for (int j = 0; j < 16; ++j) lf[j] = bl[j];
#pragma unroll
        for (int sh = 8; sh < 64; sh <<= 1) {
#pragma unroll
            for (int j = 0; j < 16; ++j) { const float o = __shfl_up(bl[j], sh); bl[j] += (lane >= sh) ? o : 0.f; }
        }
        LAS float* TOT = (LAS float*)(base + HG_TOT);
        if (ttw == 7) {
#pragma unroll
            for (int j4 = 0; j4 < 4; ++j4) *(LAS f32x4*)(TOT + w4 * 128 + 16 * dc + 4 * j4) = (f32x4){bl[4 * j4], bl[4 * j4 + 1], bl[4 * j4 + 2], bl[4 * j4 + 3]};
        }
        __syncthreads();
        float bC[16];
#pragma unroll
        for (int j = 0; j < 16; ++j) bC[j] = 0.f;
#pragma unroll
        for (int w = 0; w < 4; ++w) {
#pragma unroll
            for (int j4 = 0; j4 < 4; ++j4) { const f32x4 tv = *(const LAS f32x4*)(TOT + w * 128 + 16 * dc + 4 * j4);
#pragma unroll
                for (int jj = 0; jj < 4; ++jj) { bC[4 * j4 + jj] += tv[jj]; if (w < w4) bl[4 * j4 + jj] += tv[jj]; } }
        }
        {
            float qd[16], kd[16], kl[16];
#pragma unroll
            for (int j = 0; j < 16; ++j) { const float k = 1.0f - __expf(lf[j]); qd[j] = q[j] * __expf(bl[j]); kd[j] = k * __expf(fminf(-bl[j], 80.0f)); kl[j] = k * __expf(bC[j] - bl[j]); }
            float t0[8], t1[8];
#pragma unroll
            for (int j = 0; j < 8; ++j) { t0[j] = qd[j]; t1[j] = qd[8 + j]; }
            *(LAS v4u*)(base + HG_QD + tt * KP + 32 * dc) = pack8(t0); *(LAS v4u*)(base + HG_QD + tt * KP + 32 * dc + 16) = pack8(t1);
#pragma unroll
            for (int j = 0; j < 8; ++j) { t0[j] = kd[j]; t1[j] = kd[8 + j]; }
            *(LAS v4u*)(base + HG_KD + tt * KP + 32 * dc) = pack8(t0); *(LAS v4u*)(base + HG_KD + tt * KP + 32 * dc + 16) = pack8(t1);
#pragma unroll
            for (int j = 0; j < 8; ++j) { t0[j] = kl[j]; t1[j] = kl[8 + j]; }
            *(LAS v4u*)(base + HG_KL + tt * VP + 32 * dc) = pack8(t0); *(LAS v4u*)(base + HG_KL + tt * VP + 32 * dc + 16) = pack8(t1);
            *(LAS v4u*)(base + HG_V + tt * VP + 32 * dc) = vraw0; *(LAS v4u*)(base + HG_V + tt * VP + 32 * dc + 16) = vraw1;
            if (tt == 31) {
#pragma unroll
                for (int j4 = 0; j4 < 4; ++j4) *(LAS f32x4*)(base + HG_G + 4 * (16 * dc + 4 * j4)) = (f32x4){__expf(bC[4 * j4]), __expf(bC[4 * j4 + 1]), __expf(bC[4 * j4 + 2]), __expf(bC[4 * j4 + 3])};
            }
        }
        if (c + 1 < nch) {
            const int p = 32 * (c + 1) + tt; const size_t m = (size_t)(mbase + (dir ? (n - 1 - p) : p));
            const bf16* zr = Z + m * INW + hd * 128 + 16 * dc; const float* fr = LOGF + m * 2048 + dir * 1024 + hd * 128 + 16 * dc;
            pq[0] = *(const v4u*)(zr + 5120); pq[1] = *(const v4u*)(zr + 5128); pv[0] = *(const v4u*)(zr + 8192); pv[1] = *(const v4u*)(zr + 8200);
#pragma unroll
            for (int j = 0; j < 4; ++j) pf[j] = *(const f32x4*)(fr + 4 * j);
        }
        __syncthreads();
        const int g = (lane >> 4) & 1, q4 = (lane & 15) >> 2, p4 = lane & 3;
        f32x16 X;
#pragma unroll
        for (int i = 0; i < 16; ++i) X[i] = 0.f;
        {   const LAS unsigned char* kp = base + HG_KD + r * KP + 16 * h; const LAS unsigned char* qp = base + HG_QD + r * KP + 16 * h;
#pragma unroll
            for (int ks = 0; ks < 8; ++ks) X = MFMA32(*(const LAS bf16x8*)(kp + 32 * ks), *(const LAS bf16x8*)(qp + 32 * ks), X); }
#pragma unroll
        for (int i = 0; i < 16; ++i) { const int srow = (i & 3) + 8 * (i >> 2) + 4 * h; X[i] = (srow <= r) ? X[i] : 0.f; }
        f32x16 O;
#pragma unroll
        for (int i = 0; i < 16; ++i) O[i] = 0.f;
        {
            const LAS unsigned char* vp = base + HG_V + (4 * h + q4) * VP + 2 * (32 * w4 + 16 * g) + 8 * p4;
            O = MFMA32(pack_regs(X, 0), tr_pair(vp, vp + 8 * VP), O);
            O = MFMA32(pack_regs(X, 1), tr_pair(vp + 16 * VP, vp + 24 * VP), O);
        }
        {
            const LAS unsigned char* qp = base + HG_QD + r * KP + 8 * h;
#pragma unroll
            for (int dt = 0; dt < 4; ++dt)
#pragma unroll
                for (int st = 0; st < 2; ++st) {
                    const s16x4 lo = *(const LAS s16x4*)(qp + 2 * (32 * dt + 16 * st)), hi = *(const LAS s16x4*)(qp + 2 * (32 * dt + 16 * st + 8));
                    O = MFMA32(__builtin_shufflevector(lo, hi, 0, 1, 2, 3, 4, 5, 6, 7), pack_regs(S[dt], st), O);
                }
        }
        {
            const LAS float* G = (const LAS float*)(base + HG_G);
            const LAS unsigned char* vp = base + HG_V + (8 * h + q4) * VP + 2 * (32 * w4 + 16 * g) + 8 * p4;
            const bf16x8 vb0 = tr_pair(vp, vp + 4 * VP), vb1 = tr_pair(vp + 16 * VP, vp + 20 * VP);
#pragma unroll
            for (int dt = 0; dt < 4; ++dt) {
#pragma unroll
                for (int g4 = 0; g4 < 4; ++g4) { const f32x4 gv = *(const LAS f32x4*)(G + 32 * dt + 8 * g4 + 4 * h);
#pragma unroll
                    for (int jj = 0; jj < 4; ++jj) S[dt][4 * g4 + jj] *= gv[jj]; }
                const LAS unsigned char* kp = base + HG_KL + (8 * h + q4) * VP + 2 * (32 * dt + 16 * g) + 8 * p4;
                S[dt] = MFMA32(tr_pair(kp, kp + 4 * VP), vb0, S[dt]);
                S[dt] = MFMA32(tr_pair(kp + 16 * VP, kp + 20 * VP), vb1, S[dt]);
            }
        }
        {
#pragma unroll
            for (int i = 0; i < 16; ++i) { const int t = 32 * c + (i & 3) + 8 * (i >> 2) + 4 * h; const int pos = dir ? (n - 1 - t) : t;
                Og[(size_t)(mbase + pos) * 1024 + hd * 128 + 32 * w4 + r] = O[i]; }
        }
        __syncthreads();
    }
    if (!lat) {
        float* so = a.out + OUT_S + ((((size_t)b * 4 + l) * 2 + dir) * 8 + hd) * 16384 + 32 * w4 + r;
#pragma unroll
        for (int dt = 0; dt < 4; ++dt)
#pragma unroll
            for (int i = 0; i < 16; ++i) so[(size_t)(32 * dt + (i & 3) + 8 * (i >> 2) + 4 * h) * 128] = S[dt][i];
    }
    __syncthreads();
    {
        const float* OFp = (const float*)(a.ws + WS_OF); const float* OBp = (const float*)(a.ws + WS_OB);
        const int e16 = 16 * (F.tid & 7);
        for (int t0 = 0; t0 < n; t0 += 64) {
            const size_t m = (size_t)(mbase + t0 + (F.tid >> 3));
            float o[16]; float ss = 0.f;
#pragma unroll
            for (int j = 0; j < 4; ++j) { const f32x4 p = *((const f32x4*)(OFp + m * 1024 + hd * 128 + e16) + j), qv = *((const f32x4*)(OBp + m * 1024 + hd * 128 + e16) + j);
                const f32x4 sv = p + qv; o[4 * j] = sv.x; o[4 * j + 1] = sv.y; o[4 * j + 2] = sv.z; o[4 * j + 3] = sv.w; ss += (sv.x * sv.x + sv.y * sv.y) + (sv.z * sv.z + sv.w * sv.w); }
            ss += __shfl_xor(ss, 1); ss += __shfl_xor(ss, 2); ss += __shfl_xor(ss, 4);
            const float rn = 1.0f / sqrtf(ss * (1.0f / 128.0f) + EPS);
            float g0[8], g1[8];
            unpack8(*(const v4u*)(Z + m * INW + 9216 + hd * 128 + e16), g0); unpack8(*(const v4u*)(Z + m * INW + 9216 + hd * 128 + e16 + 8), g1);
            float y0[8], y1[8];
#pragma unroll
            for (int j = 0; j < 8; ++j) { y0[j] = o[j] * rn * g0[j]; y1[j] = o[8 + j] * rn * g1[j]; }
            *(v4u*)(Y + m * YW + 2048 + hd * 128 + e16) = pack8(y0); *(v4u*)(Y + m * YW + 2048 + hd * 128 + e16 + 8) = pack8(y1);
        }
    }
    __syncthreads();
}

__device__ __forceinline__ const Args* args_ptr() { unsigned long long p = (unsigned long long)__builtin_amdgcn_kernarg_segment_ptr(); asm volatile("" : "+s"(p)); return (const Args*)(const void __attribute__((address_space(4)))*)p; }
__device__ __forceinline__ Ctx make_ctx() {
    Ctx F; int t = threadIdx.x; asm volatile("" : "+v"(t));
    unsigned z = 0; asm volatile("" : "+s"(z));
    F.lds = (LAS unsigned char*)(uintptr_t)z;
    F.tid = t; F.lane = t & 63; F.wave = __builtin_amdgcn_readfirstlane(t >> 6);
    F.G = gridDim.x; { const int bx = blockIdx.x; F.vcu = (F.G % 8 == 0) ? (bx % 8) * (F.G / 8) + bx / 8 : bx; }
    return F;
}
constexpr int NU_HL = 16, NU_AL = 256, NU_HC = 256, NU_AC = 256, NU_A = 640, NU_M1 = NU_HL + NU_AL + NU_HC + NU_AC + NU_A;
#ifndef PROBE_UT
#define PROBE_UT (-1)
#endif
__device__ __forceinline__ void phase_mixers(int l, int qslot) {
    for (;;) {
        int u;
        {   const Args& a = *args_ptr(); const Ctx F = make_ctx();
            unsigned* head = (unsigned*)(a.ws + WS_CTL) + CW_Q + 64 * qslot;
            volatile LAS unsigned* bc = (volatile LAS unsigned*)(F.lds + LDSCTL_OFF) + 4;
            __syncthreads();
            if (F.tid == 0) bc[0] = __hip_atomic_fetch_add(head, 1u, __ATOMIC_RELAXED, __HIP_MEMORY_SCOPE_AGENT);
            __syncthreads();
            u = (int)bc[0]; }
        u = __builtin_amdgcn_readfirstlane(u);
        if (u >= NU_M1) break;
        if (u < NU_HL) { for (int rr = 0; rr < (PROBE_UT == 0 ? 2 : 1); ++rr) { const Args& a = *args_ptr(); const Ctx F = make_ctx(); unitHgrn(a, F, l, true, u >> 3, u & 7); } continue; }
        u -= NU_HL;
        if (u < NU_AL) { for (int rr = 0; rr < (PROBE_UT == 1 ? 2 : 1); ++rr) { const Args& a = *args_ptr(); const Ctx F = make_ctx(); unitAttnLat(a, F, l, u); } continue; }
        u -= NU_AL;
        if (u < NU_HC) { for (int rr = 0; rr < (PROBE_UT == 2 ? 2 : 1); ++rr) { const Args& a = *args_ptr(); const Ctx F = make_ctx(); unitHgrn(a, F, l, false, u >> 3, u & 7); } continue; }
        u -= NU_HC;
        if (u < NU_AC) { for (int rr = 0; rr < (PROBE_UT == 3 ? 2 : 1); ++rr) { const Args& a = *args_ptr(); const Ctx F = make_ctx(); unitAttnCtx(a, F, u); } continue; }
        u -= NU_AC;
        for (int rr = 0; rr < (PROBE_UT == 4 ? 2 : 1); ++rr) { const Args& a = *args_ptr(); const Ctx F = make_ctx(); unitA(a, F, l, u); }
    }
}

__global__ void __launch_bounds__(NTHR, 2) fwd(Args a_in) {
    extern __shared__ __attribute__((aligned(16))) unsigned char lds_raw[];
    volatile LAS unsigned* MISC = (volatile LAS unsigned*)((LAS unsigned char*)lds_raw + LDSCTL_OFF);
    for (int u = threadIdx.x; u < 256; u += NTHR) MISC[u] = 0u;
    __syncthreads();
    const int lo = a_in.ph_lo, hi = a_in.ph_hi;
    const bool multi = (hi - lo) > 1;
    XcdBarrier bar; bar.bar = (unsigned*)(a_in.ws + WS_CTL) + CW_BAR; bar.x = 0; bar.st = MISC;
    if (multi) bar = xcd_barrier_post((unsigned*)(a_in.ws + WS_CTL) + CW_BAR, MISC);
#ifndef PMASK
#define PMASK 0xFFFFFFFFu
#endif
#define PM(b) ((PMASK >> (b)) & 1u)
#define IN(k) (lo <= (k) && (k) < hi)
#define SEAM(k) do { if (IN(k) && IN((k) + 1)) xcd_barrier(bar); } while (0)
#ifndef PROBE_P
#define PROBE_P (-1)
#define PROBE_N 0
#define PROBE_L 1
#endif
#define REP_BEGIN(k) for (int rep = 0; rep < ((PROBE_P == (k) && l == PROBE_L) ? 1 + PROBE_N : 1); ++rep) {
#define REP_END(k) if (PROBE_P == (k) && l == PROBE_L && rep < PROBE_N) xcd_barrier(bar); }

    if (PM(0) && IN(PH_PRO)) { const int l = PROBE_L; REP_BEGIN(0) const Args& a = *args_ptr(); const Ctx F = make_ctx(); phase_prologue(a, F); REP_END(0) SEAM(PH_PRO); }
    if (PM(1) && IN(PH_T1)) { const int l = PROBE_L; REP_BEGIN(1) const Args& a = *args_ptr(); const Ctx F = make_ctx(); const float* MOD = (const float*)(a.ws + WS_MOD);
        rownorm_phase(a, F, true, nullptr, nullptr, nullptr, true, a.norm_g + 0, MOD + 1 * 2048, MOD + 0 * 2048); REP_END(1) SEAM(PH_T1); }

    for (int l = 0; l < DEPTH; ++l) {
        const int pb = PH_L0 + l * PH_PER_LAYER;
        if (PM(2) && IN(pb + 0)) { REP_BEGIN(2)
            const Args& a = *args_ptr(); const Ctx F = make_ctx(); unsigned char* ws = a.ws; const bf16* wl = (const bf16*)(ws + WS_WT) + (size_t)l * WL_ELEMS;
            pg8::Gemm g{(const bf16*)(ws + WS_H), wl + OFF_IN, MTOK, INW, DM, DM, DM, 0}; pg8::StaticOrder S; S.init(MTOK, INW, F.G, (int)blockIdx.x);
            EpiIn E{(bf16*)(ws + WS_Z), (float*)(ws + WS_LOGF), (const float*)(ws + WS_LB) + l * 1024, a.out + OUT_K + (size_t)l * 262144, a.out + OUT_V + (size_t)l * 262144};
            pg8::gemm_phase<EpiIn, pg8::StaticOrder, true, true>(F.lds, g, S, E);
            REP_END(2) SEAM(pb + 0);
        }
        if (PM(3) && IN(pb + 1)) { REP_BEGIN(3) phase_mixers(l, l + 4 * rep); REP_END(3) SEAM(pb + 1); }
        if (PM(5) && IN(pb + 3)) { REP_BEGIN(5)
            const Args& a = *args_ptr(); const Ctx F = make_ctx(); unsigned char* ws = a.ws; const bf16* wl = (const bf16*)(ws + WS_WT) + (size_t)l * WL_ELEMS;
            pg8::StaticOrder S; S.init(MTOK, DM, F.G, (int)blockIdx.x);
            pg8::Gemm g{(const bf16*)(ws + WS_Y), wl + OFF_UP, MTOK, DM, YW, YW, YW, 0}; EpiUpK E{(const bf16*)(ws + WS_Z) + 10240, (bf16*)(ws + WS_MG)};
            pg8::gemm_phase<EpiUpK, pg8::StaticOrder, true, true>(F.lds, g, S, E);
            REP_END(5) SEAM(pb + 3);
        }
        if (PM(6) && IN(pb + 4)) { REP_BEGIN(6)
            {   const Args& a = *args_ptr(); const Ctx F = make_ctx(); unsigned char* ws = a.ws; const bf16* wl = (const bf16*)(ws + WS_WT) + (size_t)l * WL_ELEMS;
                pg8::Gemm g{(const bf16*)(ws + WS_MG), wl + OFF_OUT, NCTX, DM, DM, DM, DM, 0}; pg8::StaticOrder S; S.init(NCTX, DM, F.G, (int)blockIdx.x);
                EpiF32P E{(float*)(ws + WS_T), DM, 0}; pg8::gemm_phase<EpiF32P, pg8::StaticOrder, true, true>(F.lds, g, S, E); }
            {   const Args& a = *args_ptr(); const Ctx F = make_ctx(); unsigned char* ws = a.ws; const bf16* wl = (const bf16*)(ws + WS_WT) + (size_t)l * WL_ELEMS;
                pg8::Gemm g{(const bf16*)(ws + WS_MG) + (size_t)NCTX * DM, wl + OFF_OUT, NLAT, DM, DM / 4, DM, DM, (DM / 4) * 2}; pg8::SplitOrder S; S.init(F.G, (int)blockIdx.x);
                EpiF32P E{(float*)(ws + WS_TP), DM, TPQ}; pg8::gemm_phase<EpiF32P, pg8::SplitOrder, true, true>(F.lds, g, S, E); }
            REP_END(6) SEAM(pb + 4);
        }
        if (PM(7) && IN(pb + 5)) { REP_BEGIN(7) const Args& a = *args_ptr(); const Ctx F = make_ctx(); const float* modl = (const float*)(a.ws + WS_MOD) + (size_t)l * 3 * 12288; const float* gl = a.norm_g + (size_t)l * 4 * DM;
            rownorm_phase(a, F, false, (const float*)(a.ws + WS_T), modl + 2 * 2048, gl + 1 * DM, true, gl + 2 * DM, modl + 4 * 2048, modl + 3 * 2048); REP_END(7) SEAM(pb + 5); }
        if (PM(8) && IN(pb + 6)) { REP_BEGIN(8)
            const Args& a = *args_ptr(); const Ctx F = make_ctx(); unsigned char* ws = a.ws; const bf16* wl = (const bf16*)(ws + WS_WT) + (size_t)l * WL_ELEMS;
            pg8::Gemm g{(const bf16*)(ws + WS_H), wl + OFF_FI, MTOK, NFI, DM, DM, DM, 0}; pg8::StaticOrder S; S.init(MTOK, NFI, F.G, (int)blockIdx.x);
            EpiSwi E{(bf16*)(ws + WS_ACT)}; pg8::gemm_phase<EpiSwi, pg8::StaticOrder, true, true>(F.lds, g, S, E);
            REP_END(8) SEAM(pb + 6);
        }
        if (PM(9) && IN(pb + 7)) { REP_BEGIN(9)
            {   const Args& a = *args_ptr(); const Ctx F = make_ctx(); unsigned char* ws = a.ws; const bf16* wl = (const bf16*)(ws + WS_WT) + (size_t)l * WL_ELEMS;
                pg8::Gemm g{(const bf16*)(ws + WS_ACT), wl + OFF_FO, NCTX, DM, DFF, DFF, DFF, 0}; pg8::StaticOrder S; S.init(NCTX, DM, F.G, (int)blockIdx.x);
                EpiF32P E{(float*)(ws + WS_T), DM, 0}; pg8::gemm_phase<EpiF32P, pg8::StaticOrder, true, true>(F.lds, g, S, E); }
            {   const Args& a = *args_ptr(); const Ctx F = make_ctx(); unsigned char* ws = a.ws; const bf16* wl = (const bf16*)(ws + WS_WT) + (size_t)l * WL_ELEMS;
                pg8::Gemm g{(const bf16*)(ws + WS_ACT) + (size_t)NCTX * DFF, wl + OFF_FO, NLAT, DM, DFF / 4, DFF, DFF, (DFF / 4) * 2}; pg8::SplitOrder S; S.init(F.G, (int)blockIdx.x);
                EpiF32P E{(float*)(ws + WS_TP), DM, TPQ}; pg8::gemm_phase<EpiF32P, pg8::SplitOrder, true, true>(F.lds, g, S, E); }
            REP_END(9) SEAM(pb + 7);
        }
        if (PM(10) && IN(pb + 8)) { REP_BEGIN(10)
            const Args& a = *args_ptr(); const Ctx F = make_ctx(); const float* MOD = (const float*)(a.ws + WS_MOD);
            const bool last = (l == DEPTH - 1); const int ln = last ? l : l + 1;
            const float* modl = MOD + (size_t)l * 3 * 12288; const float* gl = a.norm_g + (size_t)l * 4 * DM;
            const float* modn = MOD + (size_t)ln * 3 * 12288; const float* gnn = a.norm_g + (size_t)ln * 4 * DM;
            rownorm_phase(a, F, false, (const float*)(a.ws + WS_T), modl + 5 * 2048, gl + 3 * DM, !last, gnn + 0, modn + 1 * 2048, modn + 0 * 2048);
            REP_END(10) SEAM(pb + 8);
        }
    }
#undef IN
#undef SEAM
#undef REP_BEGIN
#undef REP_END
}

#ifndef MK_ONE_LAUNCH
#define MK_ONE_LAUNCH 1
#endif
extern "C" void kernel_launch(void* const* d_in, const int* in_sizes, int n_in, void* d_out, int out_size, void* d_ws, size_t ws_size, hipStream_t stream) {
    static int grid = 0;
    if (grid == 0) {
        if (n_in != 21 || (size_t)out_size != OUT_END || ws_size < WS_END) { fprintf(stderr, "kernel_launch: unexpected shapes: n_in %d out %d ws %zu\n", n_in, out_size, ws_size); grid = -1; return; }
        int dev = 0, cus = 0, per_cu = 0;
        if (hipGetDevice(&dev) != hipSuccess || hipDeviceGetAttribute(&cus, hipDeviceAttributeMultiprocessorCount, dev) != hipSuccess) { grid = -1; return; }
        if (hipFuncSetAttribute((const void*)fwd, hipFuncAttributeMaxDynamicSharedMemorySize, LDS_BYTES) != hipSuccess) { fprintf(stderr, "kernel_launch: hipFuncSetAttribute failed\n"); grid = -1; return; }
        if (hipOccupancyMaxActiveBlocksPerMultiprocessor(&per_cu, (const void*)fwd, NTHR, LDS_BYTES) != hipSuccess || per_cu < 1) fprintf(stderr, "kernel_launch: occupancy query says %d\n", per_cu);
        (void)hipGetLastError();
        grid = cus;
    }
    if (grid < 0) return;
    (void)hipMemsetAsync((char*)d_ws + WS_CTL, 0, CTL_ZERO_BYTES, stream);
    Args a{};
    const float** ap = (const float**)&a;
    for (int i = 0; i < 21; ++i) ap[i] = (const float*)d_in[i];
    a.out = (float*)d_out; a.ws = (unsigned char*)d_ws;
#if MK_ONE_LAUNCH
    a.ph_lo = 0; a.ph_hi = PH_END;
    hipLaunchKernelGGL(fwd, dim3(grid), dim3(NTHR), LDS_BYTES, stream, a);
#else
    for (int p = 0; p < PH_END; ++p) { a.ph_lo = p; a.ph_hi = p + 1; hipLaunchKernelGGL(fwd, dim3(grid), dim3(NTHR), LDS_BYTES, stream, a); }
#endif
}
```

Baseline: 8.256 ms.

## Store GEMM partials in bf16, defer weight conversion, restructure epilogues and HGRN

Several independent changes land together. Output-projection and FFN-down GEMM results (including the split-K partials) are now stored as bf16 instead of fp32, which halves the workspace traffic into the row-norm phases at some cost in precision. Weight conversion for layers after the first moves out of the prologue into spare work units of each layer's mixed phase, so it overlaps other work. Other changes: epilogue branches are specialised per segment with templates, activation functions use native exp2/rcp, the pack uses a hardware bf16 convert, per-channel gate and modulate vectors are cached in LDS, loads in the up-projection epilogue are batched, and the HGRN scan loop is restructured.

```diff
diff --git a/kernel.hip b/kernel.hip
--- a/kernel.hip
+++ b/kernel.hip
@@ -206,7 +206,10 @@
 __device__ __forceinline__ float bf2f_lo(unsigned w) { return __uint_as_float(w << 16); }
 __device__ __forceinline__ float bf2f_hi(unsigned w) { return __uint_as_float(w & 0xffff0000u); }
 __device__ __forceinline__ unsigned f2bf(float f) { unsigned u = __float_as_uint(f); return (u + 0x7fffu + ((u >> 16) & 1u)) >> 16; }
-__device__ __forceinline__ unsigned pk2(float lo, float hi) { return f2bf(lo) | (f2bf(hi) << 16); }
+typedef __bf16 bf16x2_t __attribute__((ext_vector_type(2)));
+typedef float f32x2_t __attribute__((ext_vector_type(2)));
+__device__ __forceinline__ unsigned cvtpk(float lo, float hi) { const f32x2_t v = {lo, hi}; return __builtin_bit_cast(unsigned, __builtin_convertvector(v, bf16x2_t)); }
+__device__ __forceinline__ unsigned pk2(float lo, float hi) { return cvtpk(lo, hi); }
 __device__ __forceinline__ void unpack8(const v4u w, float (&f)[8]) {
     f[0] = bf2f_lo(w.x); f[1] = bf2f_hi(w.x); f[2] = bf2f_lo(w.y); f[3] = bf2f_hi(w.y); f[4] = bf2f_lo(w.z); f[5] = bf2f_hi(w.z); f[6] = bf2f_lo(w.w); f[7] = bf2f_hi(w.w); }
 __device__ __forceinline__ v4u pack8(const float (&f)[8]) { v4u w; w.x = pk2(f[0], f[1]); w.y = pk2(f[2], f[3]); w.z = pk2(f[4], f[5]); w.w = pk2(f[6], f[7]); return w; }
@@ -215,9 +218,9 @@
     for (int o = 1; o < 64; o <<= 1) v += __shfl_xor(v, o);
     return v;
 }
-__device__ __forceinline__ float sigmoidf_(float x) { return 1.0f / (1.0f + __expf(-x)); }
-__device__ __forceinline__ float siluf_(float x) { return x / (1.0f + __expf(-x)); }
-__device__ __forceinline__ float gelu_tanh_(float x) { const float y = 1.5957691216057308f * (x + 0.044715f * x * x * x); return x / (1.0f + __expf(-y)); }
+__device__ __forceinline__ float sigmoidf_(float x) { return __builtin_amdgcn_rcpf(1.0f + __builtin_amdgcn_exp2f(-1.4426950408889634f * x)); }
+__device__ __forceinline__ float siluf_(float x) { return x * __builtin_amdgcn_rcpf(1.0f + __builtin_amdgcn_exp2f(-1.4426950408889634f * x)); }
+__device__ __forceinline__ float gelu_tanh_(float x) { const float y = (-1.4426950408889634f * 1.5957691216057308f) * (x + 0.044715f * x * x * x); return x * __builtin_amdgcn_rcpf(1.0f + __builtin_amdgcn_exp2f(y)); }
 
 #define XB_TMO      128
 #define XB_XCNT(j)  (256  + 64 * (j))
@@ -283,46 +286,60 @@
 struct EpiIn {
     static constexpr bool PERM = true, AFTER_DRAIN = false, HOOK = false; static constexpr int H1 = -1, H2 = -1;
     bf16* Z; float* LOGF; const float* lbp  ; float* outK; float* outV;
-    __device__ __forceinline__ void operator()(const f32x4 (&acc)[2][2][4][2], const pg8::Unit& u, int wr, int wc, int fr, int fq) const {
+    template <int KIND>
+    __device__ __forceinline__ void body(const f32x4 (&acc)[2][2][4][2], const pg8::Unit& u, int wr, int wc, int fr, int fq) const {
+        const int row0 = u.pm * 256 + wr * 64 + fr, colt = u.pn * 256 + wc * 32 + 8 * fq;
         const int seg = u.pn >> 2;
-        const int row0 = u.pm * 256 + wr * 64 + fr, colt = u.pn * 256 + wc * 32 + 8 * fq;
 #pragma unroll
         for (int ai = 0; ai < 2; ++ai)
 #pragma unroll
             for (int m = 0; m < 4; ++m) {
                 const int row = row0 + ai * 128 + m * 16;
+                bf16* zrow = Z + (size_t)row * INW + colt;
 #pragma unroll
                 for (int bj = 0; bj < 2; ++bj) {
-                    const int col = colt + bj * 128;
                     float v[8];
 #pragma unroll
                     for (int j = 0; j < 4; ++j) { v[j] = acc[ai][bj][m][0][j]; v[4 + j] = acc[ai][bj][m][1][j]; }
-                    if (seg == 6 || seg == 7) {
-                        const float* lb = lbp + (seg - 6) * 4096 + (col - (seg == 6 ? 6144 : 7168));
+                    if (KIND == 5) {
+                        const int c2 = colt + bj * 128 - 6144;
+                        const float* lb = lbp + (seg - 6) * 4096 + (c2 & 1023);
                         float o[8];
 #pragma unroll
                         for (int j = 0; j < 8; ++j) { const float b = lb[j]; o[j] = logf(b + (1.0f - b) * sigmoidf_(v[j])); }
-                        float* dst = LOGF + (size_t)row * 2048 + (col - 6144);
+                        float* dst = LOGF + (size_t)row * 2048 + c2;
                         *(f32x4*)dst = (f32x4){o[0], o[1], o[2], o[3]}; *(f32x4*)(dst + 4) = (f32x4){o[4], o[5], o[6], o[7]};
                     } else {
-                        if (seg == 3 || seg == 4) {
-                            if (row < NCTX) { float* dst = (seg == 3 ? outK : outV) + ((size_t)(row >> 8) * 1024 + (row & 255)) * 1024 + (col - (seg == 3 ? 3072 : 4096));
+                        if (KIND == 4) {
+                            if (row < NCTX) { float* dst = (seg == 3 ? outK : outV) + ((size_t)(row >> 8) * 1024 + (row & 255)) * 1024 + (colt + bj * 128 - (seg == 3 ? 3072 : 4096));
                                 *(f32x4*)dst = (f32x4){v[0], v[1], v[2], v[3]}; *(f32x4*)(dst + 4) = (f32x4){v[4], v[5], v[6], v[7]}; }
-                        } else if (seg == 0 || seg == 1) {
+                        }
+                        if (KIND == 1) {
 #pragma unroll
                             for (int j = 0; j < 8; ++j) v[j] = gelu_tanh_(v[j]);
-                        } else if (seg == 5 || seg == 9) {
+                        }
+                        if (KIND == 2) {
 #pragma unroll
                             for (int j = 0; j < 8; ++j) v[j] = siluf_(v[j]);
-                        } else if (seg >= 10) {
+                        }
+                        if (KIND == 3) {
 #pragma unroll
                             for (int j = 0; j < 8; ++j) v[j] = sigmoidf_(v[j]);
                         }
-                        *(v4u*)(Z + (size_t)row * INW + col) = pack8(v);
+                        *(v4u*)(zrow + bj * 128) = pack8(v);
                     }
                 }
                 asm volatile("" ::: "memory");
             }
+    }
+    __device__ __forceinline__ void operator()(const f32x4 (&acc)[2][2][4][2], const pg8::Unit& u, int wr, int wc, int fr, int fq) const {
+        const int seg = u.pn >> 2;
+        if (seg >= 10) body<3>(acc, u, wr, wc, fr, fq);
+        else if (seg == 0 || seg == 1) body<1>(acc, u, wr, wc, fr, fq);
+        else if (seg == 5 || seg == 9) body<2>(acc, u, wr, wc, fr, fq);
+        else if (seg == 3 || seg == 4) body<4>(acc, u, wr, wc, fr, fq);
+        else if (seg == 6 || seg == 7) body<5>(acc, u, wr, wc, fr, fq);
+        else body<0>(acc, u, wr, wc, fr, fq);
     }
 };
 struct EpiUpK {
@@ -333,19 +350,22 @@
         const int row0 = u.pm * 256 + wr * 64 + frl, colt = u.pn * 256 + wc * 32 + 8 * fql;
         const bf16* zn = Zg + (t == 16 ? 0 : 2048);
 #pragma unroll
-        for (int ai = 0; ai < 2; ++ai)
-#pragma unroll
-            for (int m = 0; m < 4; ++m) {
-                const size_t ro = (size_t)(row0 + ai * 128 + m * 16) * INW + colt;
+        for (int ai = 0; ai < 2; ++ai) {
+            v4u nw[4][2], dw[4][2];
+#pragma unroll
+            for (int m = 0; m < 4; ++m)
+#pragma unroll
+                for (int bj = 0; bj < 2; ++bj) { const size_t ro = (size_t)(row0 + ai * 128 + m * 16) * INW + colt + bj * 128; nw[m][bj] = *(const v4u*)(zn + ro); dw[m][bj] = *(const v4u*)(zn + 2048 + ro); }
+#pragma unroll
+            for (int m = 0; m < 4; ++m)
 #pragma unroll
                 for (int bj = 0; bj < 2; ++bj) {
-                    const v4u nw = *(const v4u*)(zn + ro + bj * 128), dw = *(const v4u*)(zn + 2048 + ro + bj * 128);
-                    float gn[8], gd[8]; unpack8(nw, gn); unpack8(dw, gd);
+                    float gn[8], gd[8]; unpack8(nw[m][bj], gn); unpack8(dw[m][bj], gd);
 #pragma unroll
                     for (int j = 0; j < 4; ++j) { acc[ai][bj][m][0][j] *= gn[j] * __builtin_amdgcn_rcpf(gd[j]); acc[ai][bj][m][1][j] *= gn[4 + j] * __builtin_amdgcn_rcpf(gd[4 + j]); }
-                    asm volatile("" ::: "memory");
                 }
-            }
+            asm volatile("" ::: "memory");
+        }
     }
     __device__ __forceinline__ void operator()(const f32x4 (&acc)[2][2][4][2], const pg8::Unit& u, int wr, int wc, int fr, int fq) const {
         const int row0 = u.pm * 256 + wr * 64 + fr, colt = u.pn * 256 + wc * 32 + 8 * fq;
@@ -367,18 +387,21 @@
             }
     }
 };
-struct EpiF32P {
+struct EpiBf16P {
     static constexpr bool PERM = true, AFTER_DRAIN = false, HOOK = false; static constexpr int H1 = -1, H2 = -1;
-    float* C; int ldc; size_t kq_stride;
+    bf16* C; int ldc; size_t kq_stride;
     __device__ __forceinline__ void operator()(const f32x4 (&acc)[2][2][4][2], const pg8::Unit& u, int wr, int wc, int fr, int fq) const {
         const int row0 = u.pm * 256 + wr * 64 + fr, colt = u.pn * 256 + wc * 32 + 8 * fq;
 #pragma unroll
         for (int ai = 0; ai < 2; ++ai)
 #pragma unroll
             for (int m = 0; m < 4; ++m) {
-                float* rp = C + (size_t)u.kq * kq_stride + (size_t)(row0 + ai * 128 + m * 16) * ldc + colt;
-#pragma unroll
-                for (int bj = 0; bj < 2; ++bj) { *(f32x4*)(rp + bj * 128) = acc[ai][bj][m][0]; *(f32x4*)(rp + bj * 128 + 4) = acc[ai][bj][m][1]; }
+                bf16* rp = C + (size_t)u.kq * kq_stride + (size_t)(row0 + ai * 128 + m * 16) * ldc + colt;
+#pragma unroll
+                for (int bj = 0; bj < 2; ++bj) { float v[8];
+#pragma unroll
+                    for (int j = 0; j < 4; ++j) { v[j] = acc[ai][bj][m][0][j]; v[4 + j] = acc[ai][bj][m][1][j]; }
+                    *(v4u*)(rp + bj * 128) = pack8(v); }
             }
     }
 };
@@ -418,30 +441,29 @@
         *(v4u*)(dst + (size_t)(drow0 + n) * dld + dcol0 + 8 * c) = o; }
     asm volatile("s_waitcnt lgkmcnt(0)" ::: "memory");
 }
+constexpr int IT_IN = 32 * 256, IT_UP = 16 * 32, IT_OUT = 32 * 32, IT_FI = 32 * 176, IT_FO = 88 * 32, IT_LAYER = IT_IN + 3 * IT_UP + IT_OUT + IT_FI + IT_FO;
+__device__ __forceinline__ void cvt_layer_item(const Args& a, int l, int r, LAS float* scr, int lane) {
+    bf16* wl = (bf16*)(a.ws + WS_WT) + (size_t)l * WL_ELEMS;
+    if (r < IT_IN) { const int kb = r / 256, nb = r % 256; cvt_item(a.w_in + (size_t)l * DM * INW, INW, 64 * kb, 64 * nb, wl + OFF_IN, DM, 64 * nb, 64 * kb, scr, lane); return; }
+    r -= IT_IN;
+    if (r < 3 * IT_UP) { const int br = r / IT_UP, q = r % IT_UP, kb = q / 32, nb = q % 32;
+        const float* w = (br == 0 ? a.w_up_a : (br == 1 ? a.w_up_b : a.w_up_c)) + (size_t)l * 1024 * DM;
+        cvt_item(w, DM, 64 * kb, 64 * nb, wl + OFF_UP, YW, 64 * nb, 1024 * br + 64 * kb, scr, lane); return; }
+    r -= 3 * IT_UP;
+    if (r < IT_OUT) { const int kb = r / 32, nb = r % 32; cvt_item(a.w_out + (size_t)l * DM * DM, DM, 64 * kb, 64 * nb, wl + OFF_OUT, DM, 64 * nb, 64 * kb, scr, lane); return; }
+    r -= IT_OUT;
+    if (r < IT_FI) { const int kb = r / 176, nb = r % 176; const int n0 = 64 * nb;
+        const int drow = (n0 < DFF) ? (256 * (n0 / 128) + (n0 % 128)) : (256 * ((n0 - DFF) / 128) + 128 + ((n0 - DFF) % 128));
+        cvt_item(a.w_fi + (size_t)l * DM * NFI, NFI, 64 * kb, n0, wl + OFF_FI, DM, drow, 64 * kb, scr, lane); return; }
+    r -= IT_FI;
+    { const int kb = r / 32, nb = r % 32; cvt_item(a.w_fo + (size_t)l * DFF * DM, DM, 64 * kb, 64 * nb, wl + OFF_FO, DFF, 64 * nb, 64 * kb, scr, lane); }
+}
 __device__ __forceinline__ void phase_prologue(const Args& a, const Ctx& F) {
     unsigned char* ws = a.ws;
-    bf16* WT = (bf16*)(ws + WS_WT);
     {
         LAS float* scr = (LAS float*)(F.lds + F.wave * 16640);
         const int gw = F.vcu * NWAVES + F.wave, NGW = F.G * NWAVES;
-        constexpr int IT_IN = 32 * 256, IT_UP = 16 * 32, IT_OUT = 32 * 32, IT_FI = 32 * 176, IT_FO = 88 * 32, IT_LAYER = IT_IN + 3 * IT_UP + IT_OUT + IT_FI + IT_FO;
-        for (int it = gw; it < DEPTH * IT_LAYER; it += NGW) {
-            const int l = it / IT_LAYER; int r = it % IT_LAYER;
-            bf16* wl = WT + (size_t)l * WL_ELEMS;
-            if (r < IT_IN) { const int kb = r / 256, nb = r % 256; cvt_item(a.w_in + (size_t)l * DM * INW, INW, 64 * kb, 64 * nb, wl + OFF_IN, DM, 64 * nb, 64 * kb, scr, F.lane); continue; }
-            r -= IT_IN;
-            if (r < 3 * IT_UP) { const int br = r / IT_UP, q = r % IT_UP, kb = q / 32, nb = q % 32;
-                const float* w = (br == 0 ? a.w_up_a : (br == 1 ? a.w_up_b : a.w_up_c)) + (size_t)l * 1024 * DM;
-                cvt_item(w, DM, 64 * kb, 64 * nb, wl + OFF_UP, YW, 64 * nb, 1024 * br + 64 * kb, scr, F.lane); continue; }
-            r -= 3 * IT_UP;
-            if (r < IT_OUT) { const int kb = r / 32, nb = r % 32; cvt_item(a.w_out + (size_t)l * DM * DM, DM, 64 * kb, 64 * nb, wl + OFF_OUT, DM, 64 * nb, 64 * kb, scr, F.lane); continue; }
-            r -= IT_OUT;
-            if (r < IT_FI) { const int kb = r / 176, nb = r % 176; const int n0 = 64 * nb;
-                const int drow = (n0 < DFF) ? (256 * (n0 / 128) + (n0 % 128)) : (256 * ((n0 - DFF) / 128) + 128 + ((n0 - DFF) % 128));
-                cvt_item(a.w_fi + (size_t)l * DM * NFI, NFI, 64 * kb, n0, wl + OFF_FI, DM, drow, 64 * kb, scr, F.lane); continue; }
-            r -= IT_FI;
-            { const int kb = r / 32, nb = r % 32; cvt_item(a.w_fo + (size_t)l * DFF * DM, DM, 64 * kb, 64 * nb, wl + OFF_FO, DFF, 64 * nb, 64 * kb, scr, F.lane); }
-        }
+        for (int it = gw; it < IT_LAYER; it += NGW) cvt_layer_item(a, 0, it, scr, F.lane);
     }
     __syncthreads();
     {
@@ -489,9 +511,15 @@
     }
 }
 
-__device__ __forceinline__ void rownorm_phase(const Args& a, const Ctx& F, bool first, const float* T, const float* gate  , const float* gpost,
+__device__ __forceinline__ void rownorm_phase(const Args& a, const Ctx& F, bool first, const bf16* T, const float* gate  , const float* gpost,
                                               bool write_h, const float* gn, const float* scv, const float* shv  ) {
-    float* X = a.out + OUT_Y; bf16* H = (bf16*)(a.ws + WS_H); const float* TP = (const float*)(a.ws + WS_TP);
+    float* X = a.out + OUT_Y; bf16* H = (bf16*)(a.ws + WS_H); const bf16* TP = (const bf16*)(a.ws + WS_TP);
+    LAS float* V1 = (LAS float*)F.lds; LAS float* V2 = V1 + 3 * DM; LAS float* V3 = V2 + 3 * DM;
+    __syncthreads();
+    for (int i = F.tid; i < 3 * DM; i += NTHR) { const int ci = i / DM, c = i % DM;
+        if (T) V1[i] = gate[(size_t)ci * 12288 + c] * gpost[c];
+        if (write_h) { V2[i] = gn[c] * (1.0f + scv[(size_t)ci * 12288 + c]); V3[i] = shv[(size_t)ci * 12288 + c]; } }
+    __syncthreads();
     const int gw = F.vcu * NWAVES + F.wave, NGW = F.G * NWAVES;
     for (int m = gw; m < MTOK; m += NGW) {
         const int ci = (m < NCTX) ? 0 : 1 + ((m - NCTX) >> 10);
@@ -503,13 +531,14 @@
             f32x4 t[8]; float ss = 0.f;
 #pragma unroll
             for (int j = 0; j < 8; ++j) {
-                if (m < NCTX) t[j] = *((const f32x4*)(T + (size_t)m * DM) + F.lane + 64 * j);
-                else { const f32x4* tp = (const f32x4*)(TP + (size_t)(m - NCTX) * DM) + F.lane + 64 * j; t[j] = (tp[0] + tp[TPQ / 4]) + (tp[2 * (TPQ / 4)] + tp[3 * (TPQ / 4)]); }
+                if (m < NCTX) { const v2u w = *((const v2u*)(T + (size_t)m * DM) + F.lane + 64 * j); t[j] = (f32x4){bf2f_lo(w.x), bf2f_hi(w.x), bf2f_lo(w.y), bf2f_hi(w.y)}; }
+                else { const v2u* tp = (const v2u*)(TP + (size_t)(m - NCTX) * DM) + F.lane + 64 * j; const v2u w0 = tp[0], w1 = tp[TPQ / 4], w2 = tp[2 * (TPQ / 4)], w3 = tp[3 * (TPQ / 4)];
+                    t[j] = (f32x4){(bf2f_lo(w0.x) + bf2f_lo(w1.x)) + (bf2f_lo(w2.x) + bf2f_lo(w3.x)), (bf2f_hi(w0.x) + bf2f_hi(w1.x)) + (bf2f_hi(w2.x) + bf2f_hi(w3.x)),
+                                   (bf2f_lo(w0.y) + bf2f_lo(w1.y)) + (bf2f_lo(w2.y) + bf2f_lo(w3.y)), (bf2f_hi(w0.y) + bf2f_hi(w1.y)) + (bf2f_hi(w2.y) + bf2f_hi(w3.y))}; }
                 ss += (t[j].x * t[j].x + t[j].y * t[j].y) + (t[j].z * t[j].z + t[j].w * t[j].w); }
             const float r = 1.0f / sqrtf(wave_sum(ss) * (1.0f / DM) + EPS);
 #pragma unroll
-            for (int j = 0; j < 8; ++j) { const f32x4 gp = *((const f32x4*)gpost + F.lane + 64 * j), gt = *((const f32x4*)(gate + (size_t)ci * 12288) + F.lane + 64 * j);
-                x[j] += gt * (t[j] * r * gp); }
+            for (int j = 0; j < 8; ++j) { const f32x4 v1 = *((const LAS f32x4*)(V1 + ci * DM) + F.lane + 64 * j); x[j] += v1 * (t[j] * r); }
         }
         if (T || first) {
 #pragma unroll
@@ -521,12 +550,13 @@
             for (int j = 0; j < 8; ++j) ss += (x[j].x * x[j].x + x[j].y * x[j].y) + (x[j].z * x[j].z + x[j].w * x[j].w);
             const float r = 1.0f / sqrtf(wave_sum(ss) * (1.0f / DM) + EPS);
 #pragma unroll
-            for (int j = 0; j < 8; ++j) { const f32x4 g = *((const f32x4*)gn + F.lane + 64 * j), s = *((const f32x4*)(scv + (size_t)ci * 12288) + F.lane + 64 * j), b = *((const f32x4*)(shv + (size_t)ci * 12288) + F.lane + 64 * j);
-                const f32x4 h = x[j] * r * g * (s + 1.0f) + b;
+            for (int j = 0; j < 8; ++j) { const f32x4 v2 = *((const LAS f32x4*)(V2 + ci * DM) + F.lane + 64 * j), v3 = *((const LAS f32x4*)(V3 + ci * DM) + F.lane + 64 * j);
+                const f32x4 h = x[j] * r * v2 + v3;
                 v2u w; w.x = pk2(h.x, h.y); w.y = pk2(h.z, h.w);
                 *((v2u*)(H + (size_t)m * DM) + F.lane + 64 * j) = w; }
         }
     }
+    __syncthreads();
 }
 
 __device__ __forceinline__ void phase_ycnorm(const Args& a, const Ctx& F) {
@@ -552,11 +582,8 @@
 typedef short bf16x8 __attribute__((ext_vector_type(8)));
 typedef short s16x4 __attribute__((ext_vector_type(4)));
 typedef float f32x16 __attribute__((ext_vector_type(16)));
-typedef __bf16 bf16x2_t __attribute__((ext_vector_type(2)));
 typedef __bf16 bf16x4_t __attribute__((ext_vector_type(4)));
-typedef float f32x2_t __attribute__((ext_vector_type(2)));
 #define MFMA32(a, b, c) __builtin_amdgcn_mfma_f32_32x32x16_bf16((a), (b), (c), 0, 0, 0)
-__device__ __forceinline__ unsigned cvtpk(float lo, float hi) { const f32x2_t v = {lo, hi}; return __builtin_bit_cast(unsigned, __builtin_convertvector(v, bf16x2_t)); }
 __device__ __forceinline__ bf16x8 pack_regs(const f32x16& x, int s) {
     v4u p; p.x = cvtpk(x[8 * s], x[8 * s + 1]); p.y = cvtpk(x[8 * s + 2], x[8 * s + 3]); p.z = cvtpk(x[8 * s + 4], x[8 * s + 5]); p.w = cvtpk(x[8 * s + 6], x[8 * s + 7]);
     return __builtin_bit_cast(bf16x8, p);
@@ -821,151 +848,160 @@
     __syncthreads();
 }
 
-constexpr int HG_QD = 0, HG_KD = 32 * KP, HG_KL = 2 * 32 * KP, HG_V = HG_KL + 32 * VP, HG_TOT = HG_V + 32 * VP, HG_G = HG_TOT + 2048, HG_DIR = HG_G + 512;
+constexpr int HP = 272;
+constexpr int HG_QD = 0, HG_KD = 32 * HP, HG_KL = 2 * 32 * HP, HG_V = 3 * 32 * HP, HG_G = 4 * 32 * HP, HG_BUF = HG_G + 512, HG_DIR = 2 * HG_BUF;
+struct HgPre { v4u q[2], v[2]; f32x4 f[4]; };
+__device__ __forceinline__ void hg_load(HgPre& P, const bf16* Z, const float* LOGF, size_t m, int dir, int hd, int d0) {
+    const bf16* zr = Z + m * INW + hd * 128 + d0; const float* fr = LOGF + m * 2048 + dir * 1024 + hd * 128 + d0;
+    P.q[0] = *(const v4u*)(zr + 5120); P.q[1] = *(const v4u*)(zr + 5128); P.v[0] = *(const v4u*)(zr + 8192); P.v[1] = *(const v4u*)(zr + 8200);
+#pragma unroll
+    for (int j = 0; j < 4; ++j) P.f[j] = *(const f32x4*)(fr + 4 * j);
+}
+template <int CTRL, int ROWMASK> __device__ __forceinline__ float dpp_add(float x) {
+    return x + __int_as_float(__builtin_amdgcn_update_dpp(0, __float_as_int(x), CTRL, ROWMASK, 0xF, true)); }
+__device__ __forceinline__ float scan32(float x) {
+    x = dpp_add<0x111, 0xF>(x); x = dpp_add<0x112, 0xF>(x); x = dpp_add<0x114, 0xF>(x); x = dpp_add<0x118, 0xF>(x); x = dpp_add<0x142, 0xA>(x); return x; }
+__device__ __forceinline__ void hg_estep(const HgPre& P, LAS unsigned char* buf, int lane_, int w4) {
+    int lane = lane_; asm volatile("" : "+v"(lane));
+    const int tt = lane & 31, hf = lane >> 5, d0 = 32 * w4 + 16 * hf;
+    float bl[16];
+#pragma unroll
+    for (int j = 0; j < 16; ++j) bl[j] = scan32(P.f[j >> 2][j & 3]);
+    LAS unsigned char* row = buf + tt * HP + 2 * d0;
+#pragma unroll
+    for (int hh = 0; hh < 2; ++hh) {
+        float qd[8], kd[8], kl[8];
+        float q[8]; unpack8(P.q[hh], q);
+#pragma unroll
+        for (int j = 0; j < 8; ++j) { const int jj = 8 * hh + j; const float bC0 = __int_as_float(__builtin_amdgcn_readlane(__float_as_int(bl[jj]), 31)), bC1 = __int_as_float(__builtin_amdgcn_readlane(__float_as_int(bl[jj]), 63)); const float bC = hf ? bC1 : bC0; const float k = 1.0f - __expf(P.f[jj >> 2][jj & 3]);
+            qd[j] = q[j] * __expf(bl[jj]); kd[j] = k * __expf(fminf(-bl[jj], 80.0f)); kl[j] = k * __expf(bC - bl[jj]); }
+        *(LAS v4u*)(row + HG_QD + 16 * hh) = pack8(qd); *(LAS v4u*)(row + HG_KD + 16 * hh) = pack8(kd); *(LAS v4u*)(row + HG_KL + 16 * hh) = pack8(kl);
+        asm volatile("" ::: "memory");
+    }
+    *(LAS v4u*)(row + HG_V) = P.v[0]; *(LAS v4u*)(row + HG_V + 16) = P.v[1];
+    if (tt == 31) {
+#pragma unroll
+        for (int j4 = 0; j4 < 4; ++j4) *(LAS f32x4*)(buf + HG_G + 4 * (d0 + 4 * j4)) = (f32x4){__expf(bl[4 * j4]), __expf(bl[4 * j4 + 1]), __expf(bl[4 * j4 + 2]), __expf(bl[4 * j4 + 3])};
+    }
+}
+__device__ __forceinline__ void hg_mstep(f32x16 (&S)[4], const LAS unsigned char* buf, int lane_, int w4, float* Og, int c, int n, int dir, int mbase, int hd) {
+    int lane = lane_; asm volatile("" : "+v"(lane));
+    const int r = lane & 31, h = lane >> 5, g = (lane >> 4) & 1, q4 = (lane & 15) >> 2, p4 = lane & 3;
+    f32x16 X0;
+#pragma unroll
+    for (int i = 0; i < 16; ++i) X0[i] = 0.f;
+    {   const LAS unsigned char* kp = buf + HG_KD + r * HP + 16 * h; const LAS unsigned char* qp = buf + HG_QD + r * HP + 16 * h;
+#pragma unroll
+        for (int ks = 0; ks < 8; ++ks) X0 = MFMA32(*(const LAS bf16x8*)(kp + 32 * ks), *(const LAS bf16x8*)(qp + 32 * ks), X0); }
+    f32x16 O0;
+#pragma unroll
+    for (int i = 0; i < 16; ++i) O0[i] = 0.f;
+    {
+        const LAS unsigned char* qp = buf + HG_QD + r * HP + 8 * h;
+#pragma unroll
+        for (int dt = 0; dt < 4; ++dt)
+#pragma unroll
+            for (int st = 0; st < 2; ++st) {
+                const s16x4 lo = *(const LAS s16x4*)(qp + 2 * (32 * dt + 16 * st)), hi = *(const LAS s16x4*)(qp + 2 * (32 * dt + 16 * st + 8));
+                O0 = MFMA32(__builtin_shufflevector(lo, hi, 0, 1, 2, 3, 4, 5, 6, 7), pack_regs(S[dt], st), O0);
+            }
+    }
+#pragma unroll
+    for (int i = 0; i < 16; ++i) { const int srow = (i & 3) + 8 * (i >> 2) + 4 * h; X0[i] = (srow <= r) ? X0[i] : 0.f; }
+    {
+        const LAS unsigned char* vp = buf + HG_V + (4 * h + q4) * HP + 2 * (32 * w4 + 16 * g) + 8 * p4;
+        O0 = MFMA32(pack_regs(X0, 0), tr_pair(vp, vp + 8 * HP), O0);
+        O0 = MFMA32(pack_regs(X0, 1), tr_pair(vp + 16 * HP, vp + 24 * HP), O0);
+    }
+    asm volatile("" ::: "memory");
+    {
+        const LAS float* G = (const LAS float*)(buf + HG_G);
+        const LAS unsigned char* vp = buf + HG_V + (8 * h + q4) * HP + 2 * (32 * w4 + 16 * g) + 8 * p4;
+        const bf16x8 vb0 = tr_pair(vp, vp + 4 * HP), vb1 = tr_pair(vp + 16 * HP, vp + 20 * HP);
+#pragma unroll
+        for (int dt = 0; dt < 4; ++dt) {
+#pragma unroll
+            for (int g4 = 0; g4 < 4; ++g4) { const f32x4 gv = *(const LAS f32x4*)(G + 32 * dt + 8 * g4 + 4 * h);
+#pragma unroll
+                for (int jj = 0; jj < 4; ++jj) S[dt][4 * g4 + jj] *= gv[jj]; }
+            const LAS unsigned char* kp = buf + HG_KL + (8 * h + q4) * HP + 2 * (32 * dt + 16 * g) + 8 * p4;
+            S[dt] = MFMA32(tr_pair(kp, kp + 4 * HP), vb0, S[dt]);
+            S[dt] = MFMA32(tr_pair(kp + 16 * HP, kp + 20 * HP), vb1, S[dt]);
+                }
+    }
+    {
+        const int tb = 32 * c + 4 * h; const int p0 = dir ? (n - 1 - tb) : tb, stp = dir ? -1024 : 1024;
+        float* ob = Og + (size_t)mbase * 1024 + hd * 128 + 32 * w4;
+        const int o0 = p0 * 1024 + r;
+#pragma unroll
+        for (int i = 0; i < 16; ++i) ob[o0 + ((i & 3) + 8 * (i >> 2)) * stp] = O0[i];
+    }
+}
 __device__ __forceinline__ void unitHgrn(const Args& a, const Ctx& F, int l, bool lat, int b, int hd) {
     const bf16* Z = (const bf16*)(a.ws + WS_Z); const float* LOGF = (const float*)(a.ws + WS_LOGF); bf16* Y = (bf16*)(a.ws + WS_Y);
-    const int dir = F.wave >> 2, w4 = F.wave & 3, tl = F.tid & 255, lane = F.lane, r = lane & 31, h = lane >> 5;
-    float* Og = (float*)(a.ws + (dir ? WS_OB : WS_OF));
-    LAS unsigned char* base = F.lds + dir * HG_DIR;
-    const int n = lat ? 1024 : 256, mbase = lat ? NCTX + b * 1024 : b * 256, nch = n >> 5;
-    const int tt = tl >> 3, dc = tl & 7;
-    const int ttw = lane >> 3;
-    f32x16 S[4];
-    if (lat) {
-        const float* sp = a.state + ((((size_t)b * 4 + l) * 2 + dir) * 8 + hd) * 16384 + 32 * w4 + r;
-#pragma unroll
-        for (int dt = 0; dt < 4; ++dt)
-#pragma unroll
-            for (int i = 0; i < 16; ++i) S[dt][i] = sp[(size_t)(32 * dt + (i & 3) + 8 * (i >> 2) + 4 * h) * 128];
+    const int w4 = F.wave & 3, lane = F.lane;
+    LAS unsigned char* base = F.lds;
+    const int n = lat ? 1024 : 256, mbase = lat ? NCTX + b * 1024 : b * 256, nch = n >> 5, ng = 2 * nch;
+    __syncthreads();
+    if (F.wave < 4) {
+        const int tt = lane & 31, d0 = 32 * w4 + 16 * (lane >> 5);
+        HgPre P;
+        hg_load(P, Z, LOGF, (size_t)(mbase + tt), 0, hd, d0);
+        hg_estep(P, base, lane, w4);
+        {   const int g1 = 1, dir1 = (g1 >= nch), c1 = g1 - dir1 * nch, p1 = 32 * c1 + tt; hg_load(P, Z, LOGF, (size_t)(mbase + (dir1 ? (n - 1 - p1) : p1)), dir1, hd, d0); }
+        asm volatile("s_waitcnt lgkmcnt(0)" ::: "memory"); __builtin_amdgcn_s_barrier(); asm volatile("" ::: "memory");
+#pragma unroll 1
+        for (int g = 0; g < ng; ++g) {
+            if (g + 1 < ng) {
+                hg_estep(P, base + ((g + 1) & 1) * HG_BUF, lane, w4);
+                if (g + 2 < ng) { const int g2 = g + 2, dir2 = (g2 >= nch), c2 = g2 - dir2 * nch, p2 = 32 * c2 + tt; hg_load(P, Z, LOGF, (size_t)(mbase + (dir2 ? (n - 1 - p2) : p2)), dir2, hd, d0); }
+            }
+            asm volatile("s_waitcnt lgkmcnt(0)" ::: "memory"); __builtin_amdgcn_s_barrier(); asm volatile("" ::: "memory");
+        }
     } else {
-#pragma unroll
-        for (int dt = 0; dt < 4; ++dt)
-#pragma unroll
-            for (int i = 0; i < 16; ++i) S[dt][i] = 0.f;
-    }
-    v4u pq[2], pv[2]; f32x4 pf[4];
-    {   const size_t m = (size_t)(mbase + (dir ? (n - 1 - tt) : tt));
-        const bf16* zr = Z + m * INW + hd * 128 + 16 * dc; const float* fr = LOGF + m * 2048 + dir * 1024 + hd * 128 + 16 * dc;
-        pq[0] = *(const v4u*)(zr + 5120); pq[1] = *(const v4u*)(zr + 5128); pv[0] = *(const v4u*)(zr + 8192); pv[1] = *(const v4u*)(zr + 8200);
-#pragma unroll
-        for (int j = 0; j < 4; ++j) pf[j] = *(const f32x4*)(fr + 4 * j); }
-    __syncthreads();
+        const int r = lane & 31, h = lane >> 5, h512 = 512 * h;
+        f32x16 S[4];
+        if (lat) {
+            const float* sp = a.state + ((((size_t)b * 4 + l) * 2 + 0) * 8 + hd) * 16384 + 32 * w4 + r;
+#pragma unroll
+            for (int dt = 0; dt < 4; ++dt)
+#pragma unroll
+                for (int i = 0; i < 16; ++i) S[dt][i] = sp[(32 * dt + (i & 3) + 8 * (i >> 2)) * 128 + h512];
+        } else {
+#pragma unroll
+            for (int dt = 0; dt < 4; ++dt)
+#pragma unroll
+                for (int i = 0; i < 16; ++i) S[dt][i] = 0.f;
+        }
+        asm volatile("s_waitcnt lgkmcnt(0)" ::: "memory"); __builtin_amdgcn_s_barrier(); asm volatile("" ::: "memory");
 #pragma unroll 1
-    for (int c = 0; c < nch; ++c) {
-        float bl[16], q[16];
-        { float t0[8], t1[8]; unpack8(pq[0], t0); unpack8(pq[1], t1);
-#pragma unroll
-          for (int j = 0; j < 8; ++j) { q[j] = t0[j]; q[8 + j] = t1[j]; } }
-#pragma unroll
-        for (int j = 0; j < 16; ++j) bl[j] = pf[j >> 2][j & 3];
-        const v4u vraw0 = pv[0], vraw1 = pv[1];
-        float lf[16];
-#pragma unroll
-        for (int j = 0; j < 16; ++j) lf[j] = bl[j];
-#pragma unroll
-        for (int sh = 8; sh < 64; sh <<= 1) {
-#pragma unroll
-            for (int j = 0; j < 16; ++j) { const float o = __shfl_up(bl[j], sh); bl[j] += (lane >= sh) ? o : 0.f; }
-        }
-        LAS float* TOT = (LAS float*)(base + HG_TOT);
-        if (ttw == 7) {
-#pragma unroll
-            for (int j4 = 0; j4 < 4; ++j4) *(LAS f32x4*)(TOT + w4 * 128 + 16 * dc + 4 * j4) = (f32x4){bl[4 * j4], bl[4 * j4 + 1], bl[4 * j4 + 2], bl[4 * j4 + 3]};
-        }
-        __syncthreads();
-        float bC[16];
-#pragma unroll
-        for (int j = 0; j < 16; ++j) bC[j] = 0.f;
-#pragma unroll
-        for (int w = 0; w < 4; ++w) {
-#pragma unroll
-            for (int j4 = 0; j4 < 4; ++j4) { const f32x4 tv = *(const LAS f32x4*)(TOT + w * 128 + 16 * dc + 4 * j4);
-#pragma unroll
-                for (int jj = 0; jj < 4; ++jj) { bC[4 * j4 + jj] += tv[jj]; if (w < w4) bl[4 * j4 + jj] += tv[jj]; } }
-        }
-        {
-            float qd[16], kd[16], kl[16];
-#pragma unroll
-            for (int j = 0; j < 16; ++j) { const float k = 1.0f - __expf(lf[j]); qd[j] = q[j] * __expf(bl[j]); kd[j] = k * __expf(fminf(-bl[j], 80.0f)); kl[j] = k * __expf(bC[j] - bl[j]); }
-            float t0[8], t1[8];
-#pragma unroll
-            for (int j = 0; j < 8; ++j) { t0[j] = qd[j]; t1[j] = qd[8 + j]; }
-            *(LAS v4u*)(base + HG_QD + tt * KP + 32 * dc) = pack8(t0); *(LAS v4u*)(base + HG_QD + tt * KP + 32 * dc + 16) = pack8(t1);
-#pragma unroll
-            for (int j = 0; j < 8; ++j) { t0[j] = kd[j]; t1[j] = kd[8 + j]; }
-            *(LAS v4u*)(base + HG_KD + tt * KP + 32 * dc) = pack8(t0); *(LAS v4u*)(base + HG_KD + tt * KP + 32 * dc + 16) = pack8(t1);
-#pragma unroll
-            for (int j = 0; j < 8; ++j) { t0[j] = kl[j]; t1[j] = kl[8 + j]; }
-            *(LAS v4u*)(base + HG_KL + tt * VP + 32 * dc) = pack8(t0); *(LAS v4u*)(base + HG_KL + tt * VP + 32 * dc + 16) = pack8(t1);
-            *(LAS v4u*)(base + HG_V + tt * VP + 32 * dc) = vraw0; *(LAS v4u*)(base + HG_V + tt * VP + 32 * dc + 16) = vraw1;
-            if (tt == 31) {
-#pragma unroll
-                for (int j4 = 0; j4 < 4; ++j4) *(LAS f32x4*)(base + HG_G + 4 * (16 * dc + 4 * j4)) = (f32x4){__expf(bC[4 * j4]), __expf(bC[4 * j4 + 1]), __expf(bC[4 * j4 + 2]), __expf(bC[4 * j4 + 3])};
+        for (int g = 0; g < ng; ++g) {
+            const int dir = (g >= nch), c = g - dir * nch;
+            if (g == nch) {
+                if (!lat) {
+                    float* so = a.out + OUT_S + ((((size_t)b * 4 + l) * 2 + 0) * 8 + hd) * 16384 + 32 * w4 + r;
+#pragma unroll
+                    for (int dt = 0; dt < 4; ++dt)
+#pragma unroll
+                        for (int i = 0; i < 16; ++i) { so[(32 * dt + (i & 3) + 8 * (i >> 2)) * 128 + h512] = S[dt][i]; S[dt][i] = 0.f; }
+                } else {
+                    const float* sp = a.state + ((((size_t)b * 4 + l) * 2 + 1) * 8 + hd) * 16384 + 32 * w4 + r;
+#pragma unroll
+                    for (int dt = 0; dt < 4; ++dt)
+#pragma unroll
+                        for (int i = 0; i < 16; ++i) S[dt][i] = sp[(32 * dt + (i & 3) + 8 * (i >> 2)) * 128 + h512];
+                }
             }
-        }
-        if (c + 1 < nch) {
-            const int p = 32 * (c + 1) + tt; const size_t m = (size_t)(mbase + (dir ? (n - 1 - p) : p));
-            const bf16* zr = Z + m * INW + hd * 128 + 16 * dc; const float* fr = LOGF + m * 2048 + dir * 1024 + hd * 128 + 16 * dc;
-            pq[0] = *(const v4u*)(zr + 5120); pq[1] = *(const v4u*)(zr + 5128); pv[0] = *(const v4u*)(zr + 8192); pv[1] = *(const v4u*)(zr + 8200);
-#pragma unroll
-            for (int j = 0; j < 4; ++j) pf[j] = *(const f32x4*)(fr + 4 * j);
-        }
-        __syncthreads();
-        const int g = (lane >> 4) & 1, q4 = (lane & 15) >> 2, p4 = lane & 3;
-        f32x16 X;
-#pragma unroll
-        for (int i = 0; i < 16; ++i) X[i] = 0.f;
-        {   const LAS unsigned char* kp = base + HG_KD + r * KP + 16 * h; const LAS unsigned char* qp = base + HG_QD + r * KP + 16 * h;
-#pragma unroll
-            for (int ks = 0; ks < 8; ++ks) X = MFMA32(*(const LAS bf16x8*)(kp + 32 * ks), *(const LAS bf16x8*)(qp + 32 * ks), X); }
-#pragma unroll
-        for (int i = 0; i < 16; ++i) { const int srow = (i & 3) + 8 * (i >> 2) + 4 * h; X[i] = (srow <= r) ? X[i] : 0.f; }
-        f32x16 O;
-#pragma unroll
-        for (int i = 0; i < 16; ++i) O[i] = 0.f;
-        {
-            const LAS unsigned char* vp = base + HG_V + (4 * h + q4) * VP + 2 * (32 * w4 + 16 * g) + 8 * p4;
-            O = MFMA32(pack_regs(X, 0), tr_pair(vp, vp + 8 * VP), O);
-            O = MFMA32(pack_regs(X, 1), tr_pair(vp + 16 * VP, vp + 24 * VP), O);
-        }
-        {
-            const LAS unsigned char* qp = base + HG_QD + r * KP + 8 * h;
+            hg_mstep(S, base + (g & 1) * HG_BUF, lane, w4, (float*)(a.ws + (dir ? WS_OB : WS_OF)), c, n, dir, mbase, hd);
+            asm volatile("s_waitcnt lgkmcnt(0)" ::: "memory"); __builtin_amdgcn_s_barrier(); asm volatile("" ::: "memory");
+        }
+        if (!lat) {
+            float* so = a.out + OUT_S + ((((size_t)b * 4 + l) * 2 + 1) * 8 + hd) * 16384 + 32 * w4 + r;
 #pragma unroll
             for (int dt = 0; dt < 4; ++dt)
 #pragma unroll
-                for (int st = 0; st < 2; ++st) {
-                    const s16x4 lo = *(const LAS s16x4*)(qp + 2 * (32 * dt + 16 * st)), hi = *(const LAS s16x4*)(qp + 2 * (32 * dt + 16 * st + 8));
-                    O = MFMA32(__builtin_shufflevector(lo, hi, 0, 1, 2, 3, 4, 5, 6, 7), pack_regs(S[dt], st), O);
-                }
-        }
-        {
-            const LAS float* G = (const LAS float*)(base + HG_G);
-            const LAS unsigned char* vp = base + HG_V + (8 * h + q4) * VP + 2 * (32 * w4 + 16 * g) + 8 * p4;
-            const bf16x8 vb0 = tr_pair(vp, vp + 4 * VP), vb1 = tr_pair(vp + 16 * VP, vp + 20 * VP);
-#pragma unroll
-            for (int dt = 0; dt < 4; ++dt) {
-#pragma unroll
-                for (int g4 = 0; g4 < 4; ++g4) { const f32x4 gv = *(const LAS f32x4*)(G + 32 * dt + 8 * g4 + 4 * h);
-#pragma unroll
-                    for (int jj = 0; jj < 4; ++jj) S[dt][4 * g4 + jj] *= gv[jj]; }
-                const LAS unsigned char* kp = base + HG_KL + (8 * h + q4) * VP + 2 * (32 * dt + 16 * g) + 8 * p4;
-                S[dt] = MFMA32(tr_pair(kp, kp + 4 * VP), vb0, S[dt]);
-                S[dt] = MFMA32(tr_pair(kp + 16 * VP, kp + 20 * VP), vb1, S[dt]);
-            }
-        }
-        {
-#pragma unroll
-            for (int i = 0; i < 16; ++i) { const int t = 32 * c + (i & 3) + 8 * (i >> 2) + 4 * h; const int pos = dir ? (n - 1 - t) : t;
-                Og[(size_t)(mbase + pos) * 1024 + hd * 128 + 32 * w4 + r] = O[i]; }
-        }
-        __syncthreads();
-    }
-    if (!lat) {
-        float* so = a.out + OUT_S + ((((size_t)b * 4 + l) * 2 + dir) * 8 + hd) * 16384 + 32 * w4 + r;
-#pragma unroll
-        for (int dt = 0; dt < 4; ++dt)
-#pragma unroll
-            for (int i = 0; i < 16; ++i) so[(size_t)(32 * dt + (i & 3) + 8 * (i >> 2) + 4 * h) * 128] = S[dt][i];
+                for (int i = 0; i < 16; ++i) so[(32 * dt + (i & 3) + 8 * (i >> 2)) * 128 + h512] = S[dt][i];
+        }
     }
     __syncthreads();
     {
@@ -999,7 +1035,7 @@
     F.G = gridDim.x; { const int bx = blockIdx.x; F.vcu = (F.G % 8 == 0) ? (bx % 8) * (F.G / 8) + bx / 8 : bx; }
     return F;
 }
-constexpr int NU_HL = 16, NU_AL = 256, NU_HC = 256, NU_AC = 256, NU_A = 640, NU_M1 = NU_HL + NU_AL + NU_HC + NU_AC + NU_A;
+constexpr int NU_CV = 400, NU_HL = 16, NU_AL = 256, NU_HC = 256, NU_AC = 256, NU_A = 640, NU_M1 = NU_HL + NU_AL + NU_HC + NU_AC + NU_A;
 #ifndef PROBE_UT
 #define PROBE_UT (-1)
 #endif
@@ -1014,7 +1050,14 @@
             __syncthreads();
             u = (int)bc[0]; }
         u = __builtin_amdgcn_readfirstlane(u);
-        if (u >= NU_M1) break;
+        if (u >= NU_M1) {
+            const int cu = u - NU_M1;
+            if (l >= DEPTH - 1 || cu >= NU_CV) break;
+            const Args& a = *args_ptr(); const Ctx F = make_ctx();
+            LAS float* scr = (LAS float*)(F.lds + F.wave * 16640);
+            for (int k = 0; k < 6; ++k) cvt_layer_item(a, l + 1, cu * 48 + k * 8 + F.wave, scr, F.lane);
+            continue;
+        }
         if (u < NU_HL) { for (int rr = 0; rr < (PROBE_UT == 0 ? 2 : 1); ++rr) { const Args& a = *args_ptr(); const Ctx F = make_ctx(); unitHgrn(a, F, l, true, u >> 3, u & 7); } continue; }
         u -= NU_HL;
         if (u < NU_AL) { for (int rr = 0; rr < (PROBE_UT == 1 ? 2 : 1); ++rr) { const Args& a = *args_ptr(); const Ctx F = make_ctx(); unitAttnLat(a, F, l, u); } continue; }
@@ -1074,14 +1117,14 @@
         if (PM(6) && IN(pb + 4)) { REP_BEGIN(6)
             {   const Args& a = *args_ptr(); const Ctx F = make_ctx(); unsigned char* ws = a.ws; const bf16* wl = (const bf16*)(ws + WS_WT) + (size_t)l * WL_ELEMS;
                 pg8::Gemm g{(const bf16*)(ws + WS_MG), wl + OFF_OUT, NCTX, DM, DM, DM, DM, 0}; pg8::StaticOrder S; S.init(NCTX, DM, F.G, (int)blockIdx.x);
-                EpiF32P E{(float*)(ws + WS_T), DM, 0}; pg8::gemm_phase<EpiF32P, pg8::StaticOrder, true, true>(F.lds, g, S, E); }
+                EpiBf16P E{(bf16*)(ws + WS_T), DM, 0}; pg8::gemm_phase<EpiBf16P, pg8::StaticOrder, true, true>(F.lds, g, S, E); }
             {   const Args& a = *args_ptr(); const Ctx F = make_ctx(); unsigned char* ws = a.ws; const bf16* wl = (const bf16*)(ws + WS_WT) + (size_t)l * WL_ELEMS;
                 pg8::Gemm g{(const bf16*)(ws + WS_MG) + (size_t)NCTX * DM, wl + OFF_OUT, NLAT, DM, DM / 4, DM, DM, (DM / 4) * 2}; pg8::SplitOrder S; S.init(F.G, (int)blockIdx.x);
-                EpiF32P E{(float*)(ws + WS_TP), DM, TPQ}; pg8::gemm_phase<EpiF32P, pg8::SplitOrder, true, true>(F.lds, g, S, E); }
+                EpiBf16P E{(bf16*)(ws + WS_TP), DM, TPQ}; pg8::gemm_phase<EpiBf16P, pg8::SplitOrder, true, true>(F.lds, g, S, E); }
             REP_END(6) SEAM(pb + 4);
         }
         if (PM(7) && IN(pb + 5)) { REP_BEGIN(7) const Args& a = *args_ptr(); const Ctx F = make_ctx(); const float* modl = (const float*)(a.ws + WS_MOD) + (size_t)l * 3 * 12288; const float* gl = a.norm_g + (size_t)l * 4 * DM;
-            rownorm_phase(a, F, false, (const float*)(a.ws + WS_T), modl + 2 * 2048, gl + 1 * DM, true, gl + 2 * DM, modl + 4 * 2048, modl + 3 * 2048); REP_END(7) SEAM(pb + 5); }
+            rownorm_phase(a, F, false, (const bf16*)(a.ws + WS_T), modl + 2 * 2048, gl + 1 * DM, true, gl + 2 * DM, modl + 4 * 2048, modl + 3 * 2048); REP_END(7) SEAM(pb + 5); }
         if (PM(8) && IN(pb + 6)) { REP_BEGIN(8)
             const Args& a = *args_ptr(); const Ctx F = make_ctx(); unsigned char* ws = a.ws; const bf16* wl = (const bf16*)(ws + WS_WT) + (size_t)l * WL_ELEMS;
             pg8::Gemm g{(const bf16*)(ws + WS_H), wl + OFF_FI, MTOK, NFI, DM, DM, DM, 0}; pg8::StaticOrder S; S.init(MTOK, NFI, F.G, (int)blockIdx.x);
@@ -1091,10 +1134,10 @@
         if (PM(9) && IN(pb + 7)) { REP_BEGIN(9)
             {   const Args& a = *args_ptr(); const Ctx F = make_ctx(); unsigned char* ws = a.ws; const bf16* wl = (const bf16*)(ws + WS_WT) + (size_t)l * WL_ELEMS;
                 pg8::Gemm g{(const bf16*)(ws + WS_ACT), wl + OFF_FO, NCTX, DM, DFF, DFF, DFF, 0}; pg8::StaticOrder S; S.init(NCTX, DM, F.G, (int)blockIdx.x);
-                EpiF32P E{(float*)(ws + WS_T), DM, 0}; pg8::gemm_phase<EpiF32P, pg8::StaticOrder, true, true>(F.lds, g, S, E); }
+                EpiBf16P E{(bf16*)(ws + WS_T), DM, 0}; pg8::gemm_phase<EpiBf16P, pg8::StaticOrder, true, true>(F.lds, g, S, E); }
             {   const Args& a = *args_ptr(); const Ctx F = make_ctx(); unsigned char* ws = a.ws; const bf16* wl = (const bf16*)(ws + WS_WT) + (size_t)l * WL_ELEMS;
                 pg8::Gemm g{(const bf16*)(ws + WS_ACT) + (size_t)NCTX * DFF, wl + OFF_FO, NLAT, DM, DFF / 4, DFF, DFF, (DFF / 4) * 2}; pg8::SplitOrder S; S.init(F.G, (int)blockIdx.x);
-                EpiF32P E{(float*)(ws + WS_TP), DM, TPQ}; pg8::gemm_phase<EpiF32P, pg8::SplitOrder, true, true>(F.lds, g, S, E); }
+                EpiBf16P E{(bf16*)(ws + WS_TP), DM, TPQ}; pg8::gemm_phase<EpiBf16P, pg8::SplitOrder, true, true>(F.lds, g, S, E); }
             REP_END(9) SEAM(pb + 7);
         }
         if (PM(10) && IN(pb + 8)) { REP_BEGIN(10)
@@ -1102,7 +1145,7 @@
             const bool last = (l == DEPTH - 1); const int ln = last ? l : l + 1;
             const float* modl = MOD + (size_t)l * 3 * 12288; const float* gl = a.norm_g + (size_t)l * 4 * DM;
             const float* modn = MOD + (size_t)ln * 3 * 12288; const float* gnn = a.norm_g + (size_t)ln * 4 * DM;
-            rownorm_phase(a, F, false, (const float*)(a.ws + WS_T), modl + 5 * 2048, gl + 3 * DM, !last, gnn + 0, modn + 1 * 2048, modn + 0 * 2048);
+            rownorm_phase(a, F, false, (const bf16*)(a.ws + WS_T), modl + 5 * 2048, gl + 3 * DM, !last, gnn + 0, modn + 1 * 2048, modn + 0 * 2048);
             REP_END(10) SEAM(pb + 8);
         }
     }
```

Result: faster. 7.655 ms (-7.3%).
